# Kernel optimization log

Hardware: AMD Instinct MI355X
Metric: run time of the kernel (lower is better)

## Reference

```python
"""One inference step of a hybrid autoregressive decoder (DEPTH layers) serving a prompt group and a sample group with the same weights.

Layer: adaLN-modulated RMSNorm -> single combined input projection whose columns are partitioned between a Mamba-2 SSD head group (8 heads) and a multi-head latent attention head group (8 heads) -> per-group transforms -> concat over head groups -> one output projection -> gated residual; adaLN-modulated RMSNorm -> squared-ReLU MLP -> gated residual. Final adaLN-modulated RMSNorm.

Inputs:
  x_prompt (BATCH, SEQ, D_MODEL), x_sample (DEC_BATCH, DEC_SEQ, D_MODEL)
  cache_kv_latent (DEPTH, N_PHYS, PAGE_SIZE, KV_RANK)  paged compressed KV latent (post RMSNorm)
  cache_k_rope    (DEPTH, N_PHYS, PAGE_SIZE, QK_ROPE)  paged decoupled rotary key (rotated)
  state_conv (DEPTH, DEC_BATCH, CONV_WIDTH-1, CONV_DIM) last pre-conv x/B/C rows
  state_ssm  (DEPTH, DEC_BATCH, SSD_HEADS, SSD_HEAD_DIM, SSD_STATE)
  page_table (DEC_BATCH, N_PAGES) int32, N_PAGES = PAST_LEN // PAGE_SIZE, N_PHYS = 5 * DEC_BATCH * N_PAGES // 4
  c_prompt (BATCH, D_MODEL), c_sample (DEC_BATCH, D_MODEL), then weights.
Returns the tuple:
  y_prompt (BATCH, SEQ, D_MODEL), y_sample (DEC_BATCH, DEC_SEQ, D_MODEL),
  kv_latent_prompt (DEPTH, BATCH, SEQ, KV_RANK), k_rope_prompt (DEPTH, BATCH, SEQ, QK_ROPE),
  conv_prompt (DEPTH, BATCH, CONV_WIDTH-1, CONV_DIM), ssm_prompt (DEPTH, BATCH, SSD_HEADS, SSD_HEAD_DIM, SSD_STATE),
  kv_latent_sample (DEPTH, DEC_BATCH, DEC_SEQ, KV_RANK), k_rope_sample (DEPTH, DEC_BATCH, DEC_SEQ, QK_ROPE),
  conv_sample (DEPTH, DEC_BATCH, CONV_WIDTH-1, CONV_DIM), ssm_sample (DEPTH, DEC_BATCH, SSD_HEADS, SSD_HEAD_DIM, SSD_STATE)
"""
import math
import jax
import jax.numpy as jnp
from jax import lax

D_MODEL = 1024
BATCH = 2
SEQ = 8192
DEPTH = 1
DEC_BATCH = 128
DEC_SEQ = 4
PAST_LEN = 8192
PAGE_SIZE = 128

SSD_HEADS = 8
SSD_HEAD_DIM = 64
SSD_INNER = SSD_HEADS * SSD_HEAD_DIM
SSD_GROUPS = 2
SSD_STATE = 128
CONV_WIDTH = 4
SSD_CHUNK = 128
CONV_DIM = SSD_INNER + 2 * SSD_GROUPS * SSD_STATE
MLA_HEADS = 8
QK_NOPE = 64
QK_ROPE = 32
V_DIM = 64
KV_RANK = 256
Q_RANK = 384
MLA_INNER = MLA_HEADS * V_DIM
ROPE_THETA = 10000.0
ATTN_SCALE = 1.0 / math.sqrt(QK_NOPE + QK_ROPE)
Q_BLOCK = 128
MIX_WIDTH = SSD_INNER + MLA_INNER
D_FF = 4 * D_MODEL
IN_PROJ_DIM = SSD_INNER + CONV_DIM + SSD_HEADS + Q_RANK + KV_RANK + QK_ROPE
EPS = 1e-6


def rmsnorm(x, g):
    xf = x.astype(jnp.float32)
    y = xf * lax.rsqrt(jnp.mean(xf * xf, axis=-1, keepdims=True) + EPS)
    return (y * g.astype(jnp.float32)).astype(x.dtype)


def modulate(x, g, shift, scale):
    return rmsnorm(x, g) * (1.0 + scale[:, None, :]) + shift[:, None, :]


def rope_tables(pos):
    inv = 1.0 / (ROPE_THETA ** (jnp.arange(0, QK_ROPE, 2, dtype=jnp.float32) / QK_ROPE))
    ang = pos.astype(jnp.float32)[:, None] * inv[None, :]
    return jnp.cos(ang), jnp.sin(ang)


def apply_rope(x, cos, sin):
    x1, x2 = jnp.split(x.astype(jnp.float32), 2, axis=-1)
    return jnp.concatenate([x1 * cos - x2 * sin, x1 * sin + x2 * cos], axis=-1).astype(x.dtype)


def causal_conv(xp, w, b):
    y = lax.conv_general_dilated(xp, w[:, None, :], window_strides=(1,), padding="VALID",
                                 dimension_numbers=("NWC", "WIO", "NWC"), feature_group_count=CONV_DIM)
    return y + b


def ssd_scan(xs, dt, a, bm, cm, h0, chunk):
    """Exact chunked SSD: h_t = exp(dt_t a) h_{t-1} + dt_t x_t B_t^T, y_t = h_t C_t.
    xs (b,L,H,P), dt (b,L,H), a (H), bm/cm (b,L,G,N), h0 (b,H,P,N)."""
    b, L, H, P = xs.shape
    nc = L // chunk
    rep = H // SSD_GROUPS
    f32 = jnp.float32
    xc = xs.astype(f32).reshape(b, nc, chunk, H, P)
    bc = jnp.repeat(bm.astype(f32), rep, axis=2).reshape(b, nc, chunk, H, SSD_STATE)
    cc = jnp.repeat(cm.astype(f32), rep, axis=2).reshape(b, nc, chunk, H, SSD_STATE)
    dtc = dt.reshape(b, nc, chunk, H)
    acs = jnp.cumsum(dtc * a, axis=2)
    seg = acs[:, :, :, None, :] - acs[:, :, None, :, :]
    causal = jnp.tril(jnp.ones((chunk, chunk), bool))[None, None, :, :, None]
    decay = jnp.exp(jnp.where(causal, seg, -jnp.inf))
    scores = jnp.einsum("bcihn,bcjhn->bcijh", cc, bc) * decay * dtc[:, :, None, :, :]
    y_diag = jnp.einsum("bcijh,bcjhp->bcihp", scores, xc)
    to_end = jnp.exp(acs[:, :, -1:, :] - acs) * dtc
    s_chunk = jnp.einsum("bcjhn,bcjhp->bchpn", bc, xc * to_end[..., None])
    chunk_decay = jnp.exp(acs[:, :, -1, :])

    def step(h, inp):
        dec, s = inp
        return dec[:, :, None, None] * h + s, h

    h_fin, h_prev = lax.scan(step, h0.astype(f32),
                             (jnp.moveaxis(chunk_decay, 1, 0), jnp.moveaxis(s_chunk, 1, 0)))
    h_prev = jnp.moveaxis(h_prev, 0, 1)
    y_off = jnp.einsum("bcihn,bchpn->bcihp", cc, h_prev) * jnp.exp(acs)[..., None]
    return (y_diag + y_off).reshape(b, L, H, P), h_fin


def ssd_mixer(z, xbc_pad, dt_raw, h0, lw):
    b, L, _ = z.shape
    xbc = jax.nn.silu(causal_conv(xbc_pad, lw["conv_w"], lw["conv_b"]))
    xs, bm, cm = jnp.split(xbc, [SSD_INNER, SSD_INNER + SSD_GROUPS * SSD_STATE], axis=-1)
    xs = xs.reshape(b, L, SSD_HEADS, SSD_HEAD_DIM)
    bm = bm.reshape(b, L, SSD_GROUPS, SSD_STATE)
    cm = cm.reshape(b, L, SSD_GROUPS, SSD_STATE)
    dt = jax.nn.softplus(dt_raw.astype(jnp.float32) + lw["dt_bias"].astype(jnp.float32))
    a = -jnp.exp(lw["a_log"].astype(jnp.float32))
    chunk = SSD_CHUNK if L % SSD_CHUNK == 0 else L
    y, h_fin = ssd_scan(xs, dt, a, bm, cm, h0, chunk)
    y = y + lw["d_skip"].astype(jnp.float32)[:, None] * xs.astype(jnp.float32)
    y = y.reshape(b, L, SSD_INNER) * jax.nn.silu(z.astype(jnp.float32))
    return rmsnorm(y, lw["norm_ssd_g"]).astype(z.dtype), h_fin.astype(z.dtype)


def mla_project(q_lat, kv_lat, kr_raw, pos, lw):
    b, L, _ = q_lat.shape
    q = (rmsnorm(q_lat, lw["q_norm_g"]) @ lw["w_uq"]).reshape(b, L, MLA_HEADS, QK_NOPE + QK_ROPE)
    q_nope, q_rope = jnp.split(q, [QK_NOPE], axis=-1)
    cos, sin = rope_tables(pos)
    q_rope = apply_rope(q_rope, cos[None, :, None, :], sin[None, :, None, :])
    kr = apply_rope(kr_raw, cos[None], sin[None])
    ckv = rmsnorm(kv_lat, lw["kv_norm_g"])
    q_abs = jnp.einsum("blhd,rhd->blhr", q_nope, lw["w_uk"])
    return q_abs, q_rope, ckv, kr


def mla_attend_prompt(q_abs, q_rope, ckv, kr):
    b, L = q_abs.shape[:2]
    nb = L // Q_BLOCK
    qa = jnp.moveaxis(q_abs.reshape(b, nb, Q_BLOCK, MLA_HEADS, KV_RANK), 1, 0)
    qr = jnp.moveaxis(q_rope.reshape(b, nb, Q_BLOCK, MLA_HEADS, QK_ROPE), 1, 0)
    kpos = jnp.arange(L, dtype=jnp.int32)

    def one_block(args):
        qa_b, qr_b, start = args
        s = jnp.einsum("bqhr,bkr->bhqk", qa_b, ckv) + jnp.einsum("bqhd,bkd->bhqk", qr_b, kr)
        qpos = start + jnp.arange(Q_BLOCK, dtype=jnp.int32)
        s = jnp.where(kpos[None, :] <= qpos[:, None], s.astype(jnp.float32) * ATTN_SCALE, -jnp.inf)
        p = jax.nn.softmax(s, axis=-1).astype(ckv.dtype)
        return jnp.einsum("bhqk,bkr->bqhr", p, ckv)

    o = lax.map(one_block, (qa, qr, jnp.arange(nb, dtype=jnp.int32) * Q_BLOCK))
    return jnp.moveaxis(o, 0, 1).reshape(b, L, MLA_HEADS, KV_RANK)


def mla_attend_sample(q_abs, q_rope, ckv, kr, ckv_past, kr_past):
    t = q_abs.shape[1]
    past = ckv_past.shape[1]
    s_past = jnp.einsum("bqhr,bkr->bhqk", q_abs, ckv_past) + jnp.einsum("bqhd,bkd->bhqk", q_rope, kr_past)
    s_new = jnp.einsum("bqhr,bkr->bhqk", q_abs, ckv) + jnp.einsum("bqhd,bkd->bhqk", q_rope, kr)
    causal = jnp.tril(jnp.ones((t, t), bool))
    s_new = jnp.where(causal, s_new.astype(jnp.float32) * ATTN_SCALE, -jnp.inf)
    s = jnp.concatenate([s_past.astype(jnp.float32) * ATTN_SCALE, s_new], axis=-1)
    p = jax.nn.softmax(s, axis=-1).astype(ckv.dtype)
    return (jnp.einsum("bhqk,bkr->bqhr", p[..., :past], ckv_past)
            + jnp.einsum("bhqk,bkr->bqhr", p[..., past:], ckv))


def mixer(h, pos, conv_prev, h0, ckv_past, kr_past, lw):
    b, L, _ = h.shape
    proj = h @ lw["w_in"]
    c1 = SSD_INNER
    c2 = c1 + CONV_DIM
    c3 = c2 + SSD_HEADS
    c4 = c3 + Q_RANK
    c5 = c4 + KV_RANK
    z, xbc, dt_raw, q_lat, kv_lat, kr_raw = jnp.split(proj, [c1, c2, c3, c4, c5], axis=-1)
    xbc_pad = jnp.concatenate([conv_prev.astype(xbc.dtype), xbc], axis=1)
    new_conv = xbc_pad[:, L:]
    y_ssd, h_fin = ssd_mixer(z, xbc_pad, dt_raw, h0, lw)
    q_abs, q_rope, ckv, kr = mla_project(q_lat, kv_lat, kr_raw, pos, lw)
    if ckv_past is None:
        o_lat = mla_attend_prompt(q_abs, q_rope, ckv, kr)
    else:
        o_lat = mla_attend_sample(q_abs, q_rope, ckv, kr, ckv_past, kr_past)
    o = jnp.einsum("blhr,rhd->blhd", o_lat, lw["w_uv"]).reshape(b, L, MLA_INNER)
    y_attn = rmsnorm(o, lw["norm_attn_g"])
    mix = jnp.concatenate([y_ssd, y_attn], axis=-1) @ lw["w_out"]
    return mix, ckv, kr, new_conv, h_fin


def layer_block(x, c, pos, conv_prev, h0, ckv_past, kr_past, lw):
    ada = jax.nn.silu(c) @ lw["w_ada"] + lw["b_ada"]
    sh1, sc1, g1, sh2, sc2, g2 = jnp.split(ada, 6, axis=-1)
    mix, ckv, kr, new_conv, h_fin = mixer(modulate(x, lw["norm_mix_g"], sh1, sc1), pos,
                                          conv_prev, h0, ckv_past, kr_past, lw)
    x = x + g1[:, None, :] * mix
    u = jax.nn.relu(modulate(x, lw["norm_mlp_g"], sh2, sc2) @ lw["w_up"])
    x = x + g2[:, None, :] * (jnp.square(u) @ lw["w_down"])
    return x, ckv, kr, new_conv, h_fin


def final_norm(x, c, w_ada_final, b_ada_final, norm_final_g):
    ada = jax.nn.silu(c) @ w_ada_final + b_ada_final
    shift, scale = jnp.split(ada, 2, axis=-1)
    return modulate(x, norm_final_g, shift, scale)


def setup_inputs(seed: int = 0) -> dict:
    key = jax.random.key(seed)
    ks = jax.random.split(key, 32)
    f32 = jnp.float32
    n_pages = PAST_LEN // PAGE_SIZE
    n_phys = (DEC_BATCH * n_pages * 5) // 4

    def nrm(k, shape, scale):
        return jax.random.normal(k, shape, f32) * scale

    def gain(k, n):
        return 1.0 + nrm(k, (DEPTH, n), 0.02)

    x_prompt = nrm(ks[0], (BATCH, SEQ, D_MODEL), 1.0)
    x_sample = nrm(ks[1], (DEC_BATCH, DEC_SEQ, D_MODEL), 1.0)
    cache_kv_latent = nrm(ks[2], (DEPTH, n_phys, PAGE_SIZE, KV_RANK), 1.0)
    cache_k_rope = nrm(ks[3], (DEPTH, n_phys, PAGE_SIZE, QK_ROPE), 1.0)
    state_conv = nrm(ks[4], (DEPTH, DEC_BATCH, CONV_WIDTH - 1, CONV_DIM), 1.0)
    state_ssm = nrm(ks[5], (DEPTH, DEC_BATCH, SSD_HEADS, SSD_HEAD_DIM, SSD_STATE), 0.5)
    page_table = jax.random.permutation(ks[6], n_phys)[: DEC_BATCH * n_pages].reshape(DEC_BATCH, n_pages).astype(jnp.int32)
    c_prompt = nrm(ks[7], (BATCH, D_MODEL), 1.0)
    c_sample = nrm(ks[8], (DEC_BATCH, D_MODEL), 1.0)
    w_ada = nrm(ks[9], (DEPTH, D_MODEL, 6 * D_MODEL), 0.5 * D_MODEL ** -0.5)
    b_ada = nrm(ks[10], (DEPTH, 6 * D_MODEL), 0.02)
    norm_mix_g = gain(ks[11], D_MODEL)
    w_in = nrm(ks[12], (DEPTH, D_MODEL, IN_PROJ_DIM), D_MODEL ** -0.5)
    conv_w = nrm(ks[13], (DEPTH, CONV_WIDTH, CONV_DIM), CONV_WIDTH ** -0.5)
    conv_b = nrm(ks[14], (DEPTH, CONV_DIM), 0.02)
    dt0 = jnp.exp(jax.random.uniform(ks[15], (DEPTH, SSD_HEADS), f32, math.log(1e-3), math.log(1e-1)))
    dt_bias = dt0 + jnp.log(-jnp.expm1(-dt0))
    a_log = jnp.log(jax.random.uniform(ks[16], (DEPTH, SSD_HEADS), f32, 1.0, 16.0))
    d_skip = gain(ks[17], SSD_HEADS)
    norm_ssd_g = gain(ks[18], SSD_INNER)
    q_norm_g = gain(ks[19], Q_RANK)
    kv_norm_g = gain(ks[20], KV_RANK)
    w_uq = nrm(ks[21], (DEPTH, Q_RANK, MLA_HEADS * (QK_NOPE + QK_ROPE)), Q_RANK ** -0.5)
    w_uk = nrm(ks[22], (DEPTH, KV_RANK, MLA_HEADS, QK_NOPE), KV_RANK ** -0.5)
    w_uv = nrm(ks[23], (DEPTH, KV_RANK, MLA_HEADS, V_DIM), KV_RANK ** -0.5)
    norm_attn_g = gain(ks[24], MLA_INNER)
    w_out = nrm(ks[25], (DEPTH, MIX_WIDTH, D_MODEL), MIX_WIDTH ** -0.5)
    norm_mlp_g = gain(ks[26], D_MODEL)
    w_up = nrm(ks[27], (DEPTH, D_MODEL, D_FF), D_MODEL ** -0.5)
    w_down = nrm(ks[28], (DEPTH, D_FF, D_MODEL), D_FF ** -0.5)
    w_ada_final = nrm(ks[29], (D_MODEL, 2 * D_MODEL), 0.5 * D_MODEL ** -0.5)
    b_ada_final = nrm(ks[30], (2 * D_MODEL,), 0.02)
    norm_final_g = 1.0 + nrm(ks[31], (D_MODEL,), 0.02)
    return {"x_prompt": x_prompt, "x_sample": x_sample,
            "cache_kv_latent": cache_kv_latent, "cache_k_rope": cache_k_rope,
            "state_conv": state_conv, "state_ssm": state_ssm, "page_table": page_table,
            "c_prompt": c_prompt, "c_sample": c_sample,
            "w_ada": w_ada, "b_ada": b_ada, "norm_mix_g": norm_mix_g, "w_in": w_in,
            "conv_w": conv_w, "conv_b": conv_b, "dt_bias": dt_bias, "a_log": a_log,
            "d_skip": d_skip, "norm_ssd_g": norm_ssd_g, "q_norm_g": q_norm_g,
            "kv_norm_g": kv_norm_g, "w_uq": w_uq, "w_uk": w_uk, "w_uv": w_uv,
            "norm_attn_g": norm_attn_g, "w_out": w_out, "norm_mlp_g": norm_mlp_g,
            "w_up": w_up, "w_down": w_down, "w_ada_final": w_ada_final,
            "b_ada_final": b_ada_final, "norm_final_g": norm_final_g}


def reference(x_prompt, x_sample, cache_kv_latent, cache_k_rope, state_conv, state_ssm, page_table,
              c_prompt, c_sample, w_ada, b_ada, norm_mix_g, w_in, conv_w, conv_b, dt_bias, a_log,
              d_skip, norm_ssd_g, q_norm_g, kv_norm_g, w_uq, w_uk, w_uv, norm_attn_g, w_out,
              norm_mlp_g, w_up, w_down, w_ada_final, b_ada_final, norm_final_g):
    b_p, seq = x_prompt.shape[0], x_prompt.shape[1]
    n_seq = page_table.shape[0]
    past_len = page_table.shape[1] * PAGE_SIZE
    pos_p = jnp.arange(seq, dtype=jnp.int32)
    pos_s = past_len + jnp.arange(x_sample.shape[1], dtype=jnp.int32)
    xp, xs = x_prompt, x_sample
    kvp, krp, cvp, ssp = [], [], [], []
    kvs, krs, cvs, sss = [], [], [], []
    for l in range(DEPTH):
        lw = {"w_ada": w_ada[l], "b_ada": b_ada[l], "norm_mix_g": norm_mix_g[l], "w_in": w_in[l],
              "conv_w": conv_w[l], "conv_b": conv_b[l], "dt_bias": dt_bias[l], "a_log": a_log[l],
              "d_skip": d_skip[l], "norm_ssd_g": norm_ssd_g[l], "q_norm_g": q_norm_g[l],
              "kv_norm_g": kv_norm_g[l], "w_uq": w_uq[l], "w_uk": w_uk[l], "w_uv": w_uv[l],
              "norm_attn_g": norm_attn_g[l], "w_out": w_out[l], "norm_mlp_g": norm_mlp_g[l],
              "w_up": w_up[l], "w_down": w_down[l]}
        conv0 = jnp.zeros((b_p, CONV_WIDTH - 1, CONV_DIM), x_prompt.dtype)
        h0 = jnp.zeros((b_p, SSD_HEADS, SSD_HEAD_DIM, SSD_STATE), jnp.float32)
        xp, ckv, kr, cv, hs = layer_block(xp, c_prompt, pos_p, conv0, h0, None, None, lw)
        kvp.append(ckv)
        krp.append(kr)
        cvp.append(cv)
        ssp.append(hs)
        ckv_past = cache_kv_latent[l, page_table].reshape(n_seq, past_len, KV_RANK)
        kr_past = cache_k_rope[l, page_table].reshape(n_seq, past_len, QK_ROPE)
        xs, ckv, kr, cv, hs = layer_block(xs, c_sample, pos_s, state_conv[l], state_ssm[l],
                                          ckv_past, kr_past, lw)
        kvs.append(ckv)
        krs.append(kr)
        cvs.append(cv)
        sss.append(hs)
    y_prompt = final_norm(xp, c_prompt, w_ada_final, b_ada_final, norm_final_g)
    y_sample = final_norm(xs, c_sample, w_ada_final, b_ada_final, norm_final_g)
    return (y_prompt, y_sample, jnp.stack(kvp), jnp.stack(krp), jnp.stack(cvp), jnp.stack(ssp),
            jnp.stack(kvs), jnp.stack(krs), jnp.stack(cvs), jnp.stack(sss))
```

## Files before the change

### kernel.hip

```cpp
#include <hip/hip_runtime.h>
#include <cstdio>
#include <cstdint>

#ifndef MK_PER_PHASE
#define MK_PER_PHASE 0
#endif
namespace pg8 {
#define PG8_LAS __attribute__((address_space(3)))
typedef unsigned short bf16_t;
typedef short bf16x8 __attribute__((ext_vector_type(8)));
typedef float f32x4 __attribute__((ext_vector_type(4)));
typedef unsigned u32x4 __attribute__((ext_vector_type(4)));
constexpr int BM = 256, BK = 64, HALF = 128, HTB = HALF * BK * 2  , STAGE_BYTES = 8 * HTB, NXCD = 8, WGM = 8;

__host__ __device__ __forceinline__ int lds_byte(int r, int c) { const int st = (r >> 4) * 2 + (c >> 5), rr = r & 15, cc = c & 31, ob = rr * 64 + cc * 2; return st * 1024 + (ob ^ (((ob >> 9) & 1) << 5)); }
__host__ __device__ __forceinline__ void stage_rc(int b, int& R, int& C) { const int st = b / 1024, sb = b % 1024, swz = sb ^ (((sb >> 9) & 1) << 5); R = (st >> 1) * 16 + swz / 64; C = (st & 1) * 32 + (swz % 64) / 2; }
__host__ __device__ __forceinline__ int perm32(int rho) { const int n = rho >> 4, i = rho & 15; return 8 * (i >> 2) + 4 * n + (i & 3); }

struct Unit { int pm, pn; };
struct Gemm { const bf16_t* A; const bf16_t* Bt; int M, N, K; };

struct StaticOrder {
    int nM, nN, nwg, G, c;
    __host__ __device__ void init(int M, int N, int G_, int c_) { nM = M / BM; nN = N / BM; nwg = nM * nN; G = G_; c = c_; }
    __host__ __device__ bool next(int i, Unit& u) const {
        const long L = (long)i * G + c; if (L >= nwg) return false;
        int wgid = (int)L; { const int q = nwg / NXCD, r = nwg % NXCD, xcd = wgid % NXCD, off = wgid / NXCD; wgid = (xcd < r ? xcd * (q + 1) : r * (q + 1) + (xcd - r) * q) + off; }
        const int nig = WGM * nN, gid = wgid / nig, fm = gid * WGM, gsz = (nM - fm) < WGM ? (nM - fm) : WGM;
        u.pm = fm + ((wgid % nig) % gsz); u.pn = (wgid % nig) / gsz; return true;
    }
    __device__ __forceinline__ void a_ready(const Unit&) const {}
    __device__ __forceinline__ void done(const Unit&) const {}
};

__device__ __forceinline__ unsigned cvt_pk_bf16(float lo, float hi) { unsigned r; asm volatile("v_cvt_pk_bf16_f32 %0, %1, %2" : "=v"(r) : "v"(lo), "v"(hi)); return r; }
typedef float f32x2 __attribute__((ext_vector_type(2)));
typedef unsigned u32x2 __attribute__((ext_vector_type(2)));
struct EpiProj {
    static constexpr bool PERM = true, AFTER_DRAIN = false;
    bf16_t* O; float* dtraw;
    __device__ __forceinline__ void operator()(const f32x4 (&acc)[2][2][4][2], const Unit& u, int wr, int wc, int fr, int fq) const {
        const int row0 = u.pm * BM + wr * 64 + fr, col0 = u.pn * BM + wc * 32 + 8 * fq;
#pragma unroll
        for (int ai = 0; ai < 2; ++ai)
#pragma unroll
            for (int m = 0; m < 4; ++m) { const int row = row0 + ai * HALF + m * 16; bf16_t* rowp = O + (size_t)row * 2304 + col0;
#pragma unroll
                for (int bj = 0; bj < 2; ++bj) { const f32x4 v0 = acc[ai][bj][m][0], v1 = acc[ai][bj][m][1];
                    u32x4 w; w.x = cvt_pk_bf16(v0[0], v0[1]); w.y = cvt_pk_bf16(v0[2], v0[3]); w.z = cvt_pk_bf16(v1[0], v1[1]); w.w = cvt_pk_bf16(v1[2], v1[3]);
                    *(u32x4*)(rowp + bj * HALF) = w;
                    if (col0 + bj * HALF == 2208) { *(f32x4*)(dtraw + (size_t)row * 8) = v0; *(f32x4*)(dtraw + (size_t)row * 8 + 4) = v1; } } }
    }
};
struct EpiQ {
    static constexpr bool PERM = false, AFTER_DRAIN = false;
    bf16_t* QP; bf16_t* QSN; bf16_t* QSR; const float* CS; float scl;
    __device__ __forceinline__ void operator()(const f32x4 (&acc)[2][2][4][2], const Unit& u, int wr, int wc, int fr, int fq) const {
        const int row0 = u.pm * BM + wr * 64 + fr;
#pragma unroll
        for (int ai = 0; ai < 2; ++ai)
#pragma unroll
            for (int m = 0; m < 4; ++m) { const int row = row0 + ai * HALF + m * 16; const bool isp = row < 16384; const int b = row >> 13, t = row & 8191, rs = row - 16384, l = rs & 3;
                if (u.pn < 2) {
#pragma unroll
                    for (int bj = 0; bj < 2; ++bj)
#pragma unroll
                        for (int n = 0; n < 2; ++n) { const int col = u.pn * BM + bj * HALF + wc * 32 + n * 16 + 4 * fq, h = col >> 6, d = col & 63; const f32x4 v = acc[ai][bj][m][n];
                            if (isp) { u32x2 w; w.x = cvt_pk_bf16(v[0] * scl, v[1] * scl); w.y = cvt_pk_bf16(v[2] * scl, v[3] * scl); *(u32x2*)(QP + ((size_t)(b * 8 + h) * 8192 + t) * 96 + d) = w; }
                            else { u32x2 w; w.x = cvt_pk_bf16(v[0], v[1]); w.y = cvt_pk_bf16(v[2], v[3]); *(u32x2*)(QSN + (size_t)rs * 512 + col) = w; } }
                } else {
                    const int pos = isp ? t : 8192 + l; const int i0 = 4 * fq;
                    const f32x4 c0 = *(const f32x4*)(CS + ((size_t)pos * 16 + i0) * 2), c1 = *(const f32x4*)(CS + ((size_t)pos * 16 + i0) * 2 + 4);
                    const float cs_[4] = {c0[0], c0[2], c1[0], c1[2]}, sn_[4] = {c0[1], c0[3], c1[1], c1[3]};
#pragma unroll
                    for (int bj = 0; bj < 2; ++bj) { const int h = 4 * bj + wc; const f32x4 x1 = acc[ai][bj][m][0], x2 = acc[ai][bj][m][1]; float o1[4], o2[4];
#pragma unroll
                        for (int j = 0; j < 4; ++j) { o1[j] = (x1[j] * cs_[j] - x2[j] * sn_[j]) * scl; o2[j] = (x1[j] * sn_[j] + x2[j] * cs_[j]) * scl; }
                        u32x2 w1, w2; w1.x = cvt_pk_bf16(o1[0], o1[1]); w1.y = cvt_pk_bf16(o1[2], o1[3]); w2.x = cvt_pk_bf16(o2[0], o2[1]); w2.y = cvt_pk_bf16(o2[2], o2[3]);
                        bf16_t* dst = isp ? QP + ((size_t)(b * 8 + h) * 8192 + t) * 96 + 64 + i0 : QSR + ((size_t)rs * 8 + h) * 32 + i0;
                        *(u32x2*)dst = w1; *(u32x2*)(dst + 16) = w2; }
                } }
    }
};
struct EpiKV {
    static constexpr bool PERM = true, AFTER_DRAIN = false;
    bf16_t* KP; bf16_t* VP;
    __device__ __forceinline__ void operator()(const f32x4 (&acc)[2][2][4][2], const Unit& u, int wr, int wc, int fr, int fq) const {
        const int row0 = u.pm * BM + wr * 64 + fr, col0 = u.pn * BM + wc * 32 + 8 * fq;
#pragma unroll
        for (int ai = 0; ai < 2; ++ai)
#pragma unroll
            for (int m = 0; m < 4; ++m) { const int row = row0 + ai * HALF + m * 16; const int b = row >> 13, t = row & 8191, tile = t >> 6, key = t & 63;
#pragma unroll
                for (int bj = 0; bj < 2; ++bj) { const int col = col0 + bj * HALF; const f32x4 v0 = acc[ai][bj][m][0], v1 = acc[ai][bj][m][1];
                    u32x4 w; w.x = cvt_pk_bf16(v0[0], v0[1]); w.y = cvt_pk_bf16(v0[2], v0[3]); w.z = cvt_pk_bf16(v1[0], v1[1]); w.w = cvt_pk_bf16(v1[2], v1[3]);
                    bf16_t* dst;
                    if (col < 512) { const int h = col >> 6, d = col & 63; dst = KP + ((((size_t)(b * 8 + h)) * 128 + tile) * 12 + (d >> 3)) * 512 + key * 8; }
                    else { const int cc = col - 512, h = cc >> 6, d = cc & 63; dst = VP + ((((size_t)(b * 8 + h)) * 128 + tile) * 2 + (d >> 5)) * 2048 + (key >> 4) * 512 + (key & 15) * 32 + (d & 31); }
                    *(u32x4*)dst = w; } }
    }
};
struct EpiRes {
    static constexpr bool PERM = false, AFTER_DRAIN = false;
    const float* baseP; const float* baseS; float* out; const float* ada; int goff;
    __device__ __forceinline__ void operator()(const f32x4 (&acc)[2][2][4][2], const Unit& u, int wr, int wc, int fr, int fq) const {
        const int row0 = u.pm * BM + wr * 64 + fr;
#pragma unroll
        for (int ai = 0; ai < 2; ++ai)
#pragma unroll
            for (int m = 0; m < 4; ++m) { const int row = row0 + ai * HALF + m * 16; const bool isp = row < 16384;
                const float* brow = isp ? baseP + (size_t)row * 1024 : baseS + (size_t)(row - 16384) * 1024;
                const float* g = ada + (size_t)(isp ? (row >> 13) : 2 + ((row - 16384) >> 2)) * 6144 + goff;
#pragma unroll
                for (int bj = 0; bj < 2; ++bj)
#pragma unroll
                    for (int n = 0; n < 2; ++n) { const int col = u.pn * BM + bj * HALF + wc * 32 + n * 16 + 4 * fq;
                        const f32x4 o = *(const f32x4*)(brow + col) + *(const f32x4*)(g + col) * acc[ai][bj][m][n];
                        *(f32x4*)(out + (size_t)row * 1024 + col) = o; } }
    }
};
struct EpiUp {
    static constexpr bool PERM = true, AFTER_DRAIN = false;
    bf16_t* O;
    __device__ __forceinline__ void operator()(const f32x4 (&acc)[2][2][4][2], const Unit& u, int wr, int wc, int fr, int fq) const {
        const int row0 = u.pm * BM + wr * 64 + fr, col0 = u.pn * BM + wc * 32 + 8 * fq;
#pragma unroll
        for (int ai = 0; ai < 2; ++ai)
#pragma unroll
            for (int m = 0; m < 4; ++m) { bf16_t* rowp = O + (size_t)(row0 + ai * HALF + m * 16) * 4096 + col0;
#pragma unroll
                for (int bj = 0; bj < 2; ++bj) { f32x4 v0 = acc[ai][bj][m][0], v1 = acc[ai][bj][m][1];
#pragma unroll
                    for (int j = 0; j < 4; ++j) { const float a = v0[j] > 0.f ? v0[j] : 0.f, b = v1[j] > 0.f ? v1[j] : 0.f; v0[j] = a * a; v1[j] = b * b; }
                    u32x4 w; w.x = cvt_pk_bf16(v0[0], v0[1]); w.y = cvt_pk_bf16(v0[2], v0[3]); w.z = cvt_pk_bf16(v1[0], v1[1]); w.w = cvt_pk_bf16(v1[2], v1[3]);
                    *(u32x4*)(rowp + bj * HALF) = w; } }
    }
};
template <class Epi, class Sched, bool ALIGN_EPI = false, bool SP2 = false>
__device__ __forceinline__ void gemm_phase(PG8_LAS unsigned char* lds, const Gemm g, const Sched& S, const Epi& E) {
    const int tid = threadIdx.x, wid = __builtin_amdgcn_readfirstlane(tid >> 6), lane = tid & 63, wr = wid >> 2, wc = wid & 3, fr = lane & 15, fq = lane >> 4;
    const int K = g.K, nt = K / BK;
    unsigned voffA[2], voffB[2];
#pragma unroll
    for (int i = 0; i < 2; ++i) { int R, C; stage_rc(tid * 16 + i * 8192, R, C); const int Rb = Epi::PERM ? ((R & ~31) + perm32(R & 31)) : R;
        voffA[i] = (unsigned)(R * K + C) * 2u; voffB[i] = (unsigned)(Rb * K + C) * 2u; }
    const size_t kstep = (size_t)(BK * 2);
    const size_t hstep = (size_t)HALF * K * 2;
    const size_t tstep = 2 * hstep;
    const unsigned ldsw = (unsigned)wid * 1024u;
    const int aoff = lds_byte(wr * 64 + fr, fq * 8), boff = lds_byte(wc * 32 + fr, fq * 8);
#define PG8_SA(b, h) (((b) * 2 + (h)) * HTB)
#define PG8_SB(b, h) ((4 + (b) * 2 + (h)) * HTB)
#define PG8_STAGE(bufoff, gbase, voff) do { _Pragma("unroll") for (int _i = 0; _i < 2; ++_i) \
        __builtin_amdgcn_global_load_lds((const unsigned*)((const char*)(gbase) + (voff)[_i]), (PG8_LAS unsigned*)(lds + (bufoff) + ldsw + _i * 8192), 16, 0, 0); } while (0)
#define PG8_LDA(dst, b, h) do { _Pragma("unroll") for (int m = 0; m < 4; ++m) _Pragma("unroll") for (int k = 0; k < 2; ++k) dst[m][k] = *(const PG8_LAS bf16x8*)(lds + PG8_SA(b, h) + aoff + m * 2048 + k * 1024); } while (0)
#define PG8_LDB(dst, b, h) do { _Pragma("unroll") for (int n = 0; n < 2; ++n) _Pragma("unroll") for (int k = 0; k < 2; ++k) dst[n][k] = *(const PG8_LAS bf16x8*)(lds + PG8_SB(b, h) + boff + n * 2048 + k * 1024); } while (0)
#define PG8_MMA(ai, bj, At, Bt) do { __builtin_amdgcn_s_setprio(1); _Pragma("unroll") for (int m = 0; m < 4; ++m) _Pragma("unroll") for (int n = 0; n < 2; ++n) _Pragma("unroll") for (int k = 0; k < 2; ++k) \
        acc[ai][bj][m][n] = __builtin_amdgcn_mfma_f32_16x16x32_bf16(Bt[n][k], At[m][k], acc[ai][bj][m][n], 0, 0, 0); __builtin_amdgcn_s_setprio(0); } while (0)
#define PG8_WAIT_V(n) asm volatile("s_waitcnt vmcnt(" #n ")" ::: "memory")
#define PG8_WAIT_L(n) asm volatile("s_waitcnt lgkmcnt(" #n ")" ::: "memory")
#define PG8_BAR __builtin_amdgcn_s_barrier()
#define PG8_SCHED __builtin_amdgcn_sched_barrier(0)
    Unit cur, nxt; int ui = 0;
    if (!S.next(0, cur)) return;
    f32x4 acc[2][2][4][2];
#pragma unroll
    for (int a = 0; a < 2; ++a)
#pragma unroll
        for (int b = 0; b < 2; ++b)
#pragma unroll
            for (int m = 0; m < 4; ++m)
#pragma unroll
                for (int n = 0; n < 2; ++n) acc[a][b][m][n] = (f32x4){0.f, 0.f, 0.f, 0.f};
    bf16x8 At[4][2], B0[2][2], B1[2][2];
    const char* cA = (const char*)g.A + (size_t)cur.pm * tstep; const char* cB = (const char*)g.Bt + (size_t)cur.pn * tstep;
    S.a_ready(cur);
    if constexpr (SP2) {
        PG8_STAGE(PG8_SB(0, 0), cB, voffB); PG8_STAGE(PG8_SB(0, 1), cB + hstep, voffB); PG8_STAGE(PG8_SA(0, 0), cA, voffA); PG8_STAGE(PG8_SA(0, 1), cA + hstep, voffA);
        if (wr == 1) PG8_BAR;
        PG8_WAIT_V(2); PG8_BAR;
        PG8_STAGE(PG8_SB(1, 0), cB + kstep, voffB); PG8_STAGE(PG8_SA(1, 0), cA + kstep, voffA); PG8_STAGE(PG8_SB(1, 1), cB + hstep + kstep, voffB);
        PG8_WAIT_V(6); PG8_BAR;
    } else {
        PG8_STAGE(PG8_SB(0, 0), cB, voffB); PG8_STAGE(PG8_SA(0, 0), cA, voffA); PG8_STAGE(PG8_SB(0, 1), cB + hstep, voffB); PG8_STAGE(PG8_SA(0, 1), cA + hstep, voffA);
        if (wr == 1) PG8_BAR;
        PG8_WAIT_V(4); PG8_BAR;
        PG8_STAGE(PG8_SB(1, 0), cB + kstep, voffB); PG8_STAGE(PG8_SA(1, 0), cA + kstep, voffA); PG8_STAGE(PG8_SB(1, 1), cB + hstep + kstep, voffB);
        PG8_WAIT_V(6); PG8_BAR;
    }
    for (;;) {
        const bool has_next = S.next(ui + 1, nxt);
        const char* nA = has_next ? (const char*)g.A + (size_t)nxt.pm * tstep : cA; const char* nB = has_next ? (const char*)g.Bt + (size_t)nxt.pn * tstep : cB;
        for (int t = 0; t < nt; t += 2) {
            const bool last = (t == nt - 2);
            const char* a1 = cA + (size_t)(t + 1) * kstep;
            const char* a2 = last ? nA : cA + (size_t)(t + 2) * kstep; const char* b2 = last ? nB : cB + (size_t)(t + 2) * kstep;
            const char* a3 = a2 + kstep; const char* b3 = b2 + kstep;
            if (last && has_next) S.a_ready(nxt);
            if constexpr (SP2) {
            PG8_LDB(B0, 0, 0); PG8_LDB(B1, 0, 1); PG8_SCHED; PG8_LDA(At, 0, 0); PG8_STAGE(PG8_SA(1, 1), a1 + hstep, voffA);
            PG8_WAIT_V(8); PG8_WAIT_L(0); PG8_BAR; PG8_MMA(0, 0, At, B0); PG8_MMA(0, 1, At, B1); PG8_BAR; PG8_SCHED;
            PG8_LDA(At, 0, 1); PG8_STAGE(PG8_SB(0, 0), b2, voffB); PG8_STAGE(PG8_SB(0, 1), b2 + hstep, voffB); PG8_STAGE(PG8_SA(0, 0), a2, voffA);
            PG8_WAIT_V(8); PG8_WAIT_L(0); PG8_BAR; PG8_MMA(1, 0, At, B0); PG8_MMA(1, 1, At, B1); PG8_BAR; PG8_SCHED;
            PG8_LDB(B0, 1, 0); PG8_LDB(B1, 1, 1); PG8_SCHED; PG8_LDA(At, 1, 0); PG8_STAGE(PG8_SA(0, 1), a2 + hstep, voffA);
            PG8_WAIT_V(8); PG8_WAIT_L(0); PG8_BAR; PG8_MMA(0, 0, At, B0); PG8_MMA(0, 1, At, B1); PG8_BAR; PG8_SCHED;
            PG8_LDA(At, 1, 1); PG8_STAGE(PG8_SB(1, 0), b3, voffB); PG8_STAGE(PG8_SB(1, 1), b3 + hstep, voffB); PG8_STAGE(PG8_SA(1, 0), a3, voffA);
            PG8_WAIT_V(8); PG8_WAIT_L(0); PG8_BAR; PG8_MMA(1, 0, At, B0); PG8_MMA(1, 1, At, B1); PG8_BAR; PG8_SCHED;
            } else {
            PG8_LDB(B0, 0, 0); PG8_SCHED; PG8_LDA(At, 0, 0); PG8_STAGE(PG8_SA(1, 1), a1 + hstep, voffA);
            PG8_WAIT_L(8); PG8_BAR; PG8_WAIT_L(0); PG8_MMA(0, 0, At, B0); PG8_BAR; PG8_SCHED;
            PG8_LDB(B1, 0, 1); PG8_STAGE(PG8_SB(0, 0), b2, voffB);
            PG8_BAR; PG8_WAIT_L(0); PG8_MMA(0, 1, At, B1); PG8_BAR;
            PG8_LDA(At, 0, 1); PG8_STAGE(PG8_SA(0, 0), a2, voffA);
            PG8_BAR; PG8_WAIT_L(0); PG8_MMA(1, 0, At, B0); PG8_BAR; PG8_SCHED;
            PG8_STAGE(PG8_SB(0, 1), b2 + hstep, voffB);
            PG8_WAIT_V(6); PG8_BAR; PG8_MMA(1, 1, At, B1); PG8_BAR;
            PG8_LDB(B0, 1, 0); PG8_SCHED; PG8_LDA(At, 1, 0); PG8_STAGE(PG8_SA(0, 1), a2 + hstep, voffA);
            PG8_WAIT_L(8); PG8_BAR; PG8_WAIT_L(0); PG8_MMA(0, 0, At, B0); PG8_BAR; PG8_SCHED;
            PG8_LDB(B1, 1, 1); PG8_STAGE(PG8_SB(1, 0), b3, voffB);
            PG8_BAR; PG8_WAIT_L(0); PG8_MMA(0, 1, At, B1); PG8_BAR;
            PG8_LDA(At, 1, 1); PG8_STAGE(PG8_SA(1, 0), a3, voffA);
            PG8_BAR; PG8_WAIT_L(0); PG8_MMA(1, 0, At, B0); PG8_BAR; PG8_SCHED;
            PG8_STAGE(PG8_SB(1, 1), b3 + hstep, voffB);
            PG8_WAIT_V(6); PG8_BAR; PG8_MMA(1, 1, At, B1); PG8_BAR;
            }
        }
        if constexpr (ALIGN_EPI) { if (wr == 0) PG8_BAR; }
        if constexpr (!Epi::AFTER_DRAIN) { E(acc, cur, wr, wc, fr, fq); S.done(cur); }
        if (!has_next) break;
#pragma unroll
        for (int a = 0; a < 2; ++a)
#pragma unroll
            for (int b = 0; b < 2; ++b)
#pragma unroll
                for (int m = 0; m < 4; ++m)
#pragma unroll
                    for (int n = 0; n < 2; ++n) acc[a][b][m][n] = (f32x4){0.f, 0.f, 0.f, 0.f};
        cur = nxt; cA = nA; cB = nB; ++ui;
        if constexpr (ALIGN_EPI) { if (wr == 1) PG8_BAR; }
    }
    PG8_WAIT_V(0);
    if constexpr (!ALIGN_EPI) { if (wr == 0) PG8_BAR; }
    PG8_BAR;
    if constexpr (Epi::AFTER_DRAIN) { E.fused(acc, cur, wr, wc, fr, fq, lds, wid, lane); S.done(cur); }
#undef PG8_SA
#undef PG8_SB
#undef PG8_STAGE
#undef PG8_LDA
#undef PG8_LDB
#undef PG8_MMA
#undef PG8_WAIT_V
#undef PG8_WAIT_L
#undef PG8_BAR
#undef PG8_SCHED
}
}
constexpr int DM = 1024, SEQ = 8192, MP = 16384, NSEQ = 128, MS = 512, MT = 16896, NPROJ = 2304, DFF = 4096;
constexpr float EPS = 1e-6f;
constexpr float SCL2 = 0.1472444460259031f;
constexpr size_t MiB = 1u << 20;
constexpr size_t WS_CTL = 0, CTL_ZERO_BYTES = 1 * MiB;
constexpr size_t WS_WIN = 2 * MiB, WS_WUQ = 7 * MiB, WS_WKV = 8 * MiB, WS_WOUT = 9 * MiB, WS_WUP = 11 * MiB, WS_WDOWN = 19 * MiB;
constexpr size_t WS_ADA = 27 * MiB, WS_ADAF = 31 * MiB, WS_CS = 33 * MiB, WS_DTRAW = 35 * MiB, WS_DT = 36 * MiB, WS_QSN = 37 * MiB, WS_QSR = 38 * MiB, WS_KRS = 38 * MiB + 512 * 1024;
constexpr size_t WS_OPART = 39 * MiB, WS_ML = 47 * MiB, WS_H1 = 48 * MiB, WS_PROJ = 82 * MiB, WS_XBC = 158 * MiB, WS_QN = 192 * MiB, WS_CKV = 206 * MiB;
constexpr size_t WS_QP = 216 * MiB, WS_KP = 240 * MiB, WS_VP = 264 * MiB, WS_YSSD = 280 * MiB, WS_OATT = 314 * MiB, WS_AMIX = 332 * MiB, WS_X1 = 366 * MiB, WS_U = 432 * MiB, WS_X2 = 564 * MiB, WS_SCH = 632 * MiB, WS_HP = 664 * MiB, WS_CD = 680 * MiB, WS_EACS = 681 * MiB, WS_END = 682 * MiB;
constexpr int CW_BAR = 4096;
constexpr size_t O_YP = 0, O_YS = 16777216, O_KVP = 17301504, O_KRP = 21495808, O_CVP = 22020096, O_SSP = 22026240, O_KVS = 22157312, O_KRS = 22288384, O_CVS = 22304768, O_SSS = 22697984, O_END = 31086592;
constexpr int PHASE_LDS = 143360, LDSCTL_OFF = PHASE_LDS, MISC_OFF = LDSCTL_OFF + 320, LDS_BYTES = 147456;
constexpr int NWAVES = 8, NPHASE = 13;

#define GAS __attribute__((address_space(1)))
#define LAS __attribute__((address_space(3)))
typedef unsigned short bf16;
typedef unsigned v4u __attribute__((ext_vector_type(4)));
typedef unsigned v2u __attribute__((ext_vector_type(2)));
typedef float f32x4 __attribute__((ext_vector_type(4)));
typedef float f32x16 __attribute__((ext_vector_type(16)));
typedef short bf16x8 __attribute__((ext_vector_type(8)));
typedef short s16x4 __attribute__((ext_vector_type(4)));
#define LDS_WAIT() asm volatile("s_waitcnt lgkmcnt(0)" ::: "memory")
__device__ __forceinline__ unsigned f2bf(float f) { unsigned u = __builtin_bit_cast(unsigned, f); return (u + 0x7fffu + ((u >> 16) & 1u)) >> 16; }
__device__ __forceinline__ unsigned pk2(float lo, float hi) { return f2bf(lo) | (f2bf(hi) << 16); }
__device__ __forceinline__ float bflo(unsigned w) { return __uint_as_float(w << 16); }
__device__ __forceinline__ float bfhi(unsigned w) { return __uint_as_float(w & 0xffff0000u); }
__device__ __forceinline__ float bf2f(bf16 v) { return __uint_as_float((unsigned)v << 16); }
__device__ __forceinline__ float wave_sum(float v) {
#pragma unroll
    for (int o = 1; o < 64; o <<= 1) v += __shfl_xor(v, o);
    return v;
}
__device__ __forceinline__ float siluf(float v) { return v / (1.f + __expf(-v)); }

__constant__ double ROPE_REV[16] = {0.15915494309189535, 0.08949940160889101, 0.050329212104487035, 0.0283021958306234, 0.015915494309189534, 0.008949940160889102, 0.005032921210448704, 0.00283021958306234,
    0.0015915494309189536, 0.0008949940160889102, 0.0005032921210448703, 0.00028302195830623395, 0.00015915494309189535, 8.949940160889102e-05, 5.0329212104487035e-05, 2.8302195830623396e-05};

#define XB_TMO      128
#define XB_XCNT(j)  (256  + 64 * (j))
#define XB_XSUB(j)  (1280 + 64 * (j))
#define XB_XGEN(j)  (2304 + 64 * (j))
#define XB_TOP      3328
#define XB_TOPGEN   3392
#define XCD_BAR_WORDS 3456
#define XB_SPIN_CAP (1u << 18)

__device__ __forceinline__ unsigned xb_ld(unsigned* p)              { return __hip_atomic_load(p, __ATOMIC_RELAXED, __HIP_MEMORY_SCOPE_AGENT); }
__device__ __forceinline__ unsigned xb_add(unsigned* p, unsigned v) { return __hip_atomic_fetch_add(p, v, __ATOMIC_RELAXED, __HIP_MEMORY_SCOPE_AGENT); }
__device__ __forceinline__ unsigned xb_xcc_id() { return (unsigned)__builtin_amdgcn_s_getreg((3 << 11) | 20) & 0xFu; }
#define XB_SPIN(cond, bar) do { unsigned _sp = 0; while (cond) { __builtin_amdgcn_s_sleep(1); \
    if ((++_sp & 255u) == 0u) { if (xb_ld(&(bar)[XB_TMO])) break; if (_sp > XB_SPIN_CAP) { atomicAdd(&(bar)[XB_TMO], 1u); break; } } } } while (0)

struct XcdBarrier {
    unsigned* bar; unsigned x;
    volatile LAS unsigned* st;
};

__device__ __forceinline__ XcdBarrier xcd_barrier_post(unsigned* bar, volatile LAS unsigned* st) {
    XcdBarrier b; b.bar = bar; b.x = xb_xcc_id(); b.st = st;
    if (threadIdx.x == 0) (void)xb_add(&bar[XB_XCNT(b.x)], 1u);
    return b;
}
__device__ __forceinline__ void xcd_barrier_complete(unsigned* bar, unsigned x, unsigned& nloc, unsigned& nx) {
    const unsigned G = gridDim.x * gridDim.y * gridDim.z;
    unsigned sum, cnt, mine, sp = 0u;
    for (;;) {
        sum = 0u; cnt = 0u; mine = 0u;
#pragma unroll
        for (unsigned j = 0; j < 16; ++j) { const unsigned c = xb_ld(&bar[XB_XCNT(j)]); sum += c; cnt += (c > 0u) ? 1u : 0u; mine = (j == x) ? c : mine; }
        if (sum == G) break;
        __builtin_amdgcn_s_sleep(1);
        if ((++sp & 255u) == 0u) { if (xb_ld(&bar[XB_TMO])) break; if (sp > XB_SPIN_CAP) { atomicAdd(&bar[XB_TMO], 1u); break; } }
    }
    nloc = mine > 0u ? mine : 1u; nx = cnt > 0u ? cnt : 1u;
}

__device__ __forceinline__ void xcd_barrier(const XcdBarrier& b) {
    asm volatile("s_waitcnt vmcnt(0)" ::: "memory");
    __syncthreads();
    if (threadIdx.x == 0) {
        unsigned* bar = b.bar;
        __builtin_amdgcn_s_waitcnt(0);
        unsigned nloc = b.st[0], nx = b.st[1];
        if (nloc == 0u) { xcd_barrier_complete(bar, b.x, nloc, nx); b.st[0] = nloc; b.st[1] = nx; }
        const unsigned old = xb_add(&bar[XB_XSUB(b.x)], 1u);
        const unsigned gen = old / nloc;
        if (old + 1u == (gen + 1u) * nloc) {
            __builtin_amdgcn_fence(__ATOMIC_RELEASE, "agent");
            asm volatile("s_waitcnt vmcnt(0)" ::: "memory");
            const unsigned og = xb_add(&bar[XB_TOP], 1u);
            const unsigned tg = og / nx;
            if (og + 1u == (tg + 1u) * nx) xb_add(&bar[XB_TOPGEN], 1u);
            else XB_SPIN(xb_ld(&bar[XB_TOPGEN]) == tg, bar);
            __builtin_amdgcn_fence(__ATOMIC_ACQUIRE, "agent");
            xb_add(&bar[XB_XGEN(b.x)], 1u);
            asm volatile("s_waitcnt vmcnt(0)" ::: "memory");
        } else {
            XB_SPIN(xb_ld(&bar[XB_XGEN(b.x)]) == gen, bar);
            __builtin_amdgcn_fence(__ATOMIC_ACQUIRE, "agent");
            asm volatile("s_waitcnt vmcnt(0)" ::: "memory");
        }
    }
    __syncthreads();
}

struct Args { const void* in[32]; float* out; unsigned char* ws; int ph_lo, ph_hi; };
struct Frame {
    LAS unsigned char* lds;
    volatile LAS unsigned* MISC;
    unsigned* ctl;
    int wave, vcu, G;
    const Args* ap;
    float* out; unsigned char* ws;
    __device__ __forceinline__ const void* inp(int k) const { asm volatile("" : "+s"(k)); return ap->in[k]; }
    __device__ __forceinline__ const float* xp() const { return (const float*)inp(0); }
    __device__ __forceinline__ const float* xs() const { return (const float*)inp(1); }
    __device__ __forceinline__ const float* cache_kv() const { return (const float*)inp(2); }
    __device__ __forceinline__ const float* cache_kr() const { return (const float*)inp(3); }
    __device__ __forceinline__ const float* sconv() const { return (const float*)inp(4); }
    __device__ __forceinline__ const float* sssm() const { return (const float*)inp(5); }
    __device__ __forceinline__ const int* ptab() const { return (const int*)inp(6); }
    __device__ __forceinline__ const float* cprm() const { return (const float*)inp(7); }
    __device__ __forceinline__ const float* csmp() const { return (const float*)inp(8); }
    __device__ __forceinline__ const float* w_ada() const { return (const float*)inp(9); }
    __device__ __forceinline__ const float* b_ada() const { return (const float*)inp(10); }
    __device__ __forceinline__ const float* g_mix() const { return (const float*)inp(11); }
    __device__ __forceinline__ const float* w_in() const { return (const float*)inp(12); }
    __device__ __forceinline__ const float* conv_w() const { return (const float*)inp(13); }
    __device__ __forceinline__ const float* conv_b() const { return (const float*)inp(14); }
    __device__ __forceinline__ const float* dt_bias() const { return (const float*)inp(15); }
    __device__ __forceinline__ const float* a_log() const { return (const float*)inp(16); }
    __device__ __forceinline__ const float* d_skip() const { return (const float*)inp(17); }
    __device__ __forceinline__ const float* g_ssd() const { return (const float*)inp(18); }
    __device__ __forceinline__ const float* g_q() const { return (const float*)inp(19); }
    __device__ __forceinline__ const float* g_kv() const { return (const float*)inp(20); }
    __device__ __forceinline__ const float* w_uq() const { return (const float*)inp(21); }
    __device__ __forceinline__ const float* w_uk() const { return (const float*)inp(22); }
    __device__ __forceinline__ const float* w_uv() const { return (const float*)inp(23); }
    __device__ __forceinline__ const float* g_attn() const { return (const float*)inp(24); }
    __device__ __forceinline__ const float* w_out() const { return (const float*)inp(25); }
    __device__ __forceinline__ const float* g_mlp() const { return (const float*)inp(26); }
    __device__ __forceinline__ const float* w_up() const { return (const float*)inp(27); }
    __device__ __forceinline__ const float* w_down() const { return (const float*)inp(28); }
    __device__ __forceinline__ const float* w_adaf() const { return (const float*)inp(29); }
    __device__ __forceinline__ const float* b_adaf() const { return (const float*)inp(30); }
    __device__ __forceinline__ const float* g_fin() const { return (const float*)inp(31); }
};
#define WSP(T, off) ((T*)(F.ws + (off)))

__device__ __forceinline__ int tid_fresh() { int t = threadIdx.x; asm volatile("" : "+v"(t)); return t; }
__device__ __forceinline__ int crow(int r, int hi) { return (r & 3) + 8 * (r >> 2) + 4 * hi; }
template <int MODE> __device__ __forceinline__ int srccol(int n) {
    if (MODE == 1) { if (n < 1536) return n; if (n < 2208) return n + 8; if (n < 2216) return n - 2208 + 1536; return -1; }
    if (MODE == 2) { return n < 512 ? (n >> 6) * 96 + (n & 63) : ((n - 512) >> 5) * 96 + 64 + ((n - 512) & 31); }
    return n;
}
template <int MODE> __device__ __forceinline__ void transpose_item(const float* W, int K, int Nsrc, bf16* WT, int nblk, LAS float* scr, int item, int lane) {
    const int kb = item / nblk, nb = item % nblk, k0 = 64 * kb, n0 = 32 * nb;
    const int sc = srccol<MODE>(n0 + (lane & 31));
#pragma unroll 8
    for (int i = 0; i < 32; ++i) { const int kk = 2 * i + (lane >> 5); scr[kk * 33 + (lane & 31)] = sc >= 0 ? W[(size_t)(k0 + kk) * Nsrc + sc] : 0.f; }
    LDS_WAIT(); asm volatile("" ::: "memory");
    const int c = lane & 7;
#pragma unroll
    for (int j = 0; j < 4; ++j) { const int n = (lane >> 3) + 8 * j; const LAS float* s = scr + (8 * c) * 33 + n;
        v4u o; o.x = pk2(s[0 * 33], s[1 * 33]); o.y = pk2(s[2 * 33], s[3 * 33]); o.z = pk2(s[4 * 33], s[5 * 33]); o.w = pk2(s[6 * 33], s[7 * 33]);
        *(v4u*)(WT + (size_t)(n0 + n) * K + k0 + 8 * c) = o; }
    LDS_WAIT(); asm volatile("" ::: "memory");
}

__device__ __forceinline__ void p0_prologue(Frame& F) {
    const int tid = tid_fresh(), lane = tid & 63;
    const int gw = F.vcu * NWAVES + F.wave, NGW = F.G * NWAVES;
    {
        constexpr int KST = 2064;
        for (int slab = F.vcu; slab < 256; slab += F.G) {
            const int n0 = slab * 32; const bool fin = n0 >= 6144; const float* W = fin ? F.w_adaf() : F.w_ada(); const int Nw = fin ? 2048 : 6144; const int nb = fin ? n0 - 6144 : n0;
            __syncthreads();
            { const int c = tid & 31, kp = tid >> 5;
#pragma unroll 8
              for (int p = 0; p < 32; ++p) { const int k = 2 * (p * 16 + kp); const float w0 = W[(size_t)k * Nw + nb + c], w1 = W[(size_t)(k + 1) * Nw + nb + c]; *(LAS unsigned*)(F.lds + c * KST + k * 2) = pk2(w0, w1); } }
            __syncthreads();
            if (F.wave < 5) {
                const int r32 = lane & 31, hi = lane >> 5, m = 32 * F.wave + r32;
                const float* cp = m < 2 ? F.cprm() + m * 1024 : F.csmp() + (size_t)(m < 130 ? m - 2 : 0) * 1024; const bool valid = m < 130;
                f32x16 acc = {};
#pragma unroll 4
                for (int d0 = 0; d0 < 64; ++d0) {
                    const f32x4 a0 = *(const f32x4*)(cp + 16 * d0 + 8 * hi), a1 = *(const f32x4*)(cp + 16 * d0 + 8 * hi + 4);
                    v4u w; w.x = pk2(siluf(a0[0]), siluf(a0[1])); w.y = pk2(siluf(a0[2]), siluf(a0[3])); w.z = pk2(siluf(a1[0]), siluf(a1[1])); w.w = pk2(siluf(a1[2]), siluf(a1[3]));
                    if (!valid) w = (v4u){0u, 0u, 0u, 0u};
                    const bf16x8 bq = *(const LAS bf16x8*)(F.lds + r32 * KST + (16 * d0 + 8 * hi) * 2);
                    acc = __builtin_amdgcn_mfma_f32_32x32x16_bf16(__builtin_bit_cast(bf16x8, w), bq, acc, 0, 0, 0);
                }
                const float bias = fin ? F.b_adaf()[nb + r32] : F.b_ada()[nb + r32];
                float* O = fin ? WSP(float, WS_ADAF) : WSP(float, WS_ADA); const int No = fin ? 2048 : 6144;
#pragma unroll
                for (int r = 0; r < 16; ++r) { const int mm = 32 * F.wave + crow(r, hi); if (mm < 130) O[(size_t)mm * No + nb + r32] = acc[r] + bias; }
            }
        }
        __syncthreads();
    }
    {
        LAS float* scr = (LAS float*)(F.lds + F.wave * 16384);
        constexpr int I_IN = 16 * 72, I_UQ = 6 * 24, I_KV = 4 * 32, I_OUT = 16 * 32, I_UP = 16 * 128, I_DN = 64 * 32;
        constexpr int NITEMS = I_IN + I_UQ + I_KV + I_OUT + I_UP + I_DN;
        for (int it = gw; it < NITEMS; it += NGW) {
            int r = it;
            if (r < I_IN) { transpose_item<1>(F.w_in(), 1024, 2216, WSP(bf16, WS_WIN), 72, scr, r, lane); continue; } r -= I_IN;
            if (r < I_UQ) { transpose_item<2>(F.w_uq(), 384, 768, WSP(bf16, WS_WUQ), 24, scr, r, lane); continue; } r -= I_UQ;
            if (r < I_KV) { const int nb = r % 32, kb = r / 32;
                if (nb < 16) transpose_item<0>(F.w_uk(), 256, 512, WSP(bf16, WS_WKV), 16, scr, kb * 16 + nb, lane);
                else transpose_item<0>(F.w_uv(), 256, 512, WSP(bf16, WS_WKV) + 512 * 256, 16, scr, kb * 16 + (nb - 16), lane);
                continue; } r -= I_KV;
            if (r < I_OUT) { transpose_item<0>(F.w_out(), 1024, 1024, WSP(bf16, WS_WOUT), 32, scr, r, lane); continue; } r -= I_OUT;
            if (r < I_UP) { transpose_item<0>(F.w_up(), 1024, 4096, WSP(bf16, WS_WUP), 128, scr, r, lane); continue; } r -= I_UP;
            transpose_item<0>(F.w_down(), 4096, 1024, WSP(bf16, WS_WDOWN), 32, scr, r, lane);
        }
    }
    for (int idx = (F.vcu * 512 + tid); idx < 8196 * 16; idx += F.G * 512) {
        const int pos = idx >> 4, i = idx & 15; double rev = (double)pos * ROPE_REV[i]; rev -= __builtin_rint(rev); const float fr = (float)rev;
        WSP(float, WS_CS)[2 * idx] = __builtin_amdgcn_cosf(fr); WSP(float, WS_CS)[2 * idx + 1] = __builtin_amdgcn_sinf(fr);
    }
}

__device__ __forceinline__ const float* xrow_of(Frame& F, int m) { return m < MP ? F.xp() + (size_t)m * DM : F.xs() + (size_t)(m - MP) * DM; }
__device__ __forceinline__ int arow_of(int m) { return m < MP ? (m >> 13) : 2 + ((m - MP) >> 2); }

template <bool BF16OUT> __device__ __forceinline__ void norm_mod_row(const float* xr_, const float* g, const float* sc, const float* sh, void* orow, int lane) {
    const f32x4* xr = (const f32x4*)xr_ + lane;
    f32x4 v[4]; float s2 = 0.f;
#pragma unroll
    for (int j = 0; j < 4; ++j) { v[j] = xr[64 * j]; s2 += (v[j][0] * v[j][0] + v[j][1] * v[j][1]) + (v[j][2] * v[j][2] + v[j][3] * v[j][3]); }
    const float rstd = 1.f / sqrtf(wave_sum(s2) * (1.f / 1024.f) + EPS);
#pragma unroll
    for (int j = 0; j < 4; ++j) { const f32x4 gg = ((const f32x4*)g)[lane + 64 * j], cc = ((const f32x4*)sc)[lane + 64 * j], hh = ((const f32x4*)sh)[lane + 64 * j];
        f32x4 o;
#pragma unroll
        for (int e = 0; e < 4; ++e) o[e] = v[j][e] * rstd * gg[e] * (1.f + cc[e]) + hh[e];
        if (BF16OUT) { v2u w; w.x = pk2(o[0], o[1]); w.y = pk2(o[2], o[3]); ((v2u*)orow)[lane + 64 * j] = w; }
        else ((f32x4*)orow)[lane + 64 * j] = o; }
}

__device__ __forceinline__ void p3_row(Frame& F, int row, const int lane) {
    const bf16* PROJ = WSP(bf16, WS_PROJ); const bf16* P = PROJ + (size_t)row * NPROJ;
    const bool isp = row < MP; const int b = row >> 13, rs = row - MP, s = rs >> 2, l = rs & 3; const int t = isp ? (row & 8191) : l;
#pragma unroll
    for (int half = 0; half < 2; ++half) {
        const int c0 = half * 512 + 8 * lane;
        float acc[8], cur[8];
        { const f32x4 b0 = *(const f32x4*)(F.conv_b() + c0), b1 = *(const f32x4*)(F.conv_b() + c0 + 4);
#pragma unroll
          for (int e = 0; e < 4; ++e) { acc[e] = b0[e]; acc[4 + e] = b1[e]; } }
#pragma unroll
        for (int j = 0; j < 4; ++j) {
            const int tt = t - 3 + j; float xin[8];
            if (tt >= 0) { const v4u w = *(const v4u*)(PROJ + (size_t)(row - 3 + j) * NPROJ + 512 + c0);
                xin[0] = bflo(w.x); xin[1] = bfhi(w.x); xin[2] = bflo(w.y); xin[3] = bfhi(w.y); xin[4] = bflo(w.z); xin[5] = bfhi(w.z); xin[6] = bflo(w.w); xin[7] = bfhi(w.w); }
            else if (!isp) { const float* sp = F.sconv() + ((size_t)s * 3 + (3 + tt)) * 1024 + c0; const f32x4 a0 = *(const f32x4*)sp, a1 = *(const f32x4*)(sp + 4);
#pragma unroll
                for (int e = 0; e < 4; ++e) { xin[e] = a0[e]; xin[4 + e] = a1[e]; } }
            else {
#pragma unroll
                for (int e = 0; e < 8; ++e) xin[e] = 0.f; }
            const f32x4 w0 = *(const f32x4*)(F.conv_w() + j * 1024 + c0), w1 = *(const f32x4*)(F.conv_w() + j * 1024 + c0 + 4);
#pragma unroll
            for (int e = 0; e < 4; ++e) { acc[e] += w0[e] * xin[e]; acc[4 + e] += w1[e] * xin[4 + e]; }
            if (j == 3) {
#pragma unroll
                for (int e = 0; e < 8; ++e) cur[e] = xin[e]; }
        }
        v4u o; o.x = pk2(siluf(acc[0]), siluf(acc[1])); o.y = pk2(siluf(acc[2]), siluf(acc[3])); o.z = pk2(siluf(acc[4]), siluf(acc[5])); o.w = pk2(siluf(acc[6]), siluf(acc[7]));
        *(v4u*)(WSP(bf16, WS_XBC) + (size_t)row * 1024 + c0) = o;
        float* cdst = nullptr;
        if (isp) { if (t >= SEQ - 3) cdst = F.out + O_CVP + ((size_t)b * 3 + (t - (SEQ - 3))) * 1024 + c0; }
        else { if (l >= 1) cdst = F.out + O_CVS + ((size_t)s * 3 + (l - 1)) * 1024 + c0; }
        if (cdst) { *(f32x4*)cdst = (f32x4){cur[0], cur[1], cur[2], cur[3]}; *(f32x4*)(cdst + 4) = (f32x4){cur[4], cur[5], cur[6], cur[7]}; }
    }
    if (lane < 8) { const float x = WSP(float, WS_DTRAW)[(size_t)row * 8 + lane] + F.dt_bias()[lane]; WSP(float, WS_DT)[(size_t)row * 8 + lane] = x > 20.f ? x : log1pf(__expf(x)); }
    {
        float v[6]; float s2 = 0.f;
#pragma unroll
        for (int j = 0; j < 3; ++j) { const unsigned w = *(const unsigned*)(P + 1536 + 2 * lane + 128 * j); v[2 * j] = bflo(w); v[2 * j + 1] = bfhi(w); s2 += v[2 * j] * v[2 * j] + v[2 * j + 1] * v[2 * j + 1]; }
        const float rstd = 1.f / sqrtf(wave_sum(s2) * (1.f / 384.f) + EPS);
#pragma unroll
        for (int j = 0; j < 3; ++j) { const int c = 2 * lane + 128 * j; *(unsigned*)(WSP(bf16, WS_QN) + (size_t)row * 384 + c) = pk2(v[2 * j] * rstd * F.g_q()[c], v[2 * j + 1] * rstd * F.g_q()[c + 1]); }
    }
    {
        const v2u w = *(const v2u*)(P + 1920 + 4 * lane); float v[4] = {bflo(w.x), bfhi(w.x), bflo(w.y), bfhi(w.y)};
        const float s2 = (v[0] * v[0] + v[1] * v[1]) + (v[2] * v[2] + v[3] * v[3]);
        const float rstd = 1.f / sqrtf(wave_sum(s2) * (1.f / 256.f) + EPS);
        const f32x4 g = *(const f32x4*)(F.g_kv() + 4 * lane); f32x4 o;
#pragma unroll
        for (int e = 0; e < 4; ++e) o[e] = v[e] * rstd * g[e];
        float* od = isp ? F.out + O_KVP + (size_t)row * 256 + 4 * lane : F.out + O_KVS + (size_t)rs * 256 + 4 * lane;
        *(f32x4*)od = o;
        v2u q; q.x = pk2(o[0], o[1]); q.y = pk2(o[2], o[3]); *(v2u*)(WSP(bf16, WS_CKV) + (size_t)row * 256 + 4 * lane) = q;
    }
    if (lane < 32) {
        const int i = lane & 15; const float x1 = bf2f(P[2176 + i]), x2 = bf2f(P[2176 + 16 + i]);
        const int pos = isp ? t : SEQ + l; const float c = WSP(float, WS_CS)[((size_t)pos * 16 + i) * 2], sn = WSP(float, WS_CS)[((size_t)pos * 16 + i) * 2 + 1];
        const float val = lane < 16 ? x1 * c - x2 * sn : x1 * sn + x2 * c;
        if (isp) { F.out[O_KRP + (size_t)row * 32 + lane] = val; const bf16 vb = (bf16)f2bf(val);
#pragma unroll
            for (int h = 0; h < 8; ++h) WSP(bf16, WS_KP)[((((size_t)(b * 8 + h)) * 128 + (t >> 6)) * 12 + 8 + (lane >> 3)) * 512 + (t & 63) * 8 + (lane & 7)] = vb; }
        else { F.out[O_KRS + (size_t)rs * 32 + lane] = val; WSP(bf16, WS_KRS)[(size_t)rs * 32 + lane] = (bf16)f2bf(val); }
    }
}

__device__ __forceinline__ void ssd_sample_unit(Frame& F, int u) {
    const int tid = tid_fresh(); const int s = u >> 3, h = u & 7, g = h >> 2, p = tid >> 3, nq = tid & 7;
    const float a = -__expf(F.a_log()[h]);
    const bf16* XBC = WSP(bf16, WS_XBC); const float* DT = WSP(float, WS_DT); float* Y = WSP(float, WS_YSSD);
    const size_t so = ((size_t)(s * 8 + h) * 64 + p) * 128 + 16 * nq;
    float st[16];
#pragma unroll
    for (int j = 0; j < 4; ++j) { const f32x4 v = *(const f32x4*)(F.sssm() + so + 4 * j); st[4 * j] = v[0]; st[4 * j + 1] = v[1]; st[4 * j + 2] = v[2]; st[4 * j + 3] = v[3]; }
#pragma unroll
    for (int t = 0; t < 4; ++t) {
        const size_t row = (size_t)MP + s * 4 + t; const float dtv = DT[row * 8 + h], xv = bf2f(XBC[row * 1024 + h * 64 + p]);
        const v4u b0 = *(const v4u*)(XBC + row * 1024 + 512 + g * 128 + 16 * nq), b1 = *(const v4u*)(XBC + row * 1024 + 512 + g * 128 + 16 * nq + 8);
        const v4u c0 = *(const v4u*)(XBC + row * 1024 + 768 + g * 128 + 16 * nq), c1 = *(const v4u*)(XBC + row * 1024 + 768 + g * 128 + 16 * nq + 8);
        const unsigned bw[8] = {b0.x, b0.y, b0.z, b0.w, b1.x, b1.y, b1.z, b1.w}, cw[8] = {c0.x, c0.y, c0.z, c0.w, c1.x, c1.y, c1.z, c1.w};
        const float dA = __expf(dtv * a), dx = dtv * xv; float part = 0.f;
#pragma unroll
        for (int j = 0; j < 8; ++j) { st[2 * j] = st[2 * j] * dA + dx * bflo(bw[j]); st[2 * j + 1] = st[2 * j + 1] * dA + dx * bfhi(bw[j]); part += st[2 * j] * bflo(cw[j]) + st[2 * j + 1] * bfhi(cw[j]); }
        part += __shfl_xor(part, 1); part += __shfl_xor(part, 2); part += __shfl_xor(part, 4);
        if (nq == 0) Y[row * 512 + h * 64 + p] = part;
    }
#pragma unroll
    for (int j = 0; j < 4; ++j) *(f32x4*)(F.out + O_SSS + so + 4 * j) = (f32x4){st[4 * j], st[4 * j + 1], st[4 * j + 2], st[4 * j + 3]};
}

__device__ __forceinline__ unsigned cvtpk_s(float lo, float hi) { typedef float f2 __attribute__((ext_vector_type(2))); typedef __bf16 b2 __attribute__((ext_vector_type(2))); f2 v = {lo, hi}; b2 b = __builtin_convertvector(v, b2); return __builtin_bit_cast(unsigned, b); }
__device__ __forceinline__ float rowmax32(const f32x16& p0, const f32x16& p1) {
    float a = fmaxf(p0[0], p1[0]);
#pragma unroll
    for (int r = 1; r < 16; ++r) a = fmaxf(a, fmaxf(p0[r], p1[r]));
    return fmaxf(a, __shfl_xor(a, 32));
}
__device__ __forceinline__ void pv_block(f32x16& o, unsigned vb, bf16x8 pa0, bf16x8 pa1, bf16x8 pa2, bf16x8 pa3) {
    s16x4 lo[4], hi[4];
#pragma unroll
    for (int ks = 0; ks < 4; ++ks) {
        asm volatile("ds_read_b64_tr_b16 %0,%1 offset:%c2" : "=&v"(lo[ks]) : "v"(vb), "i"(ks * 1024) : "memory");
        asm volatile("ds_read_b64_tr_b16 %0,%1 offset:%c2" : "=&v"(hi[ks]) : "v"(vb), "i"(ks * 1024 + 512) : "memory"); }
    asm volatile("s_waitcnt lgkmcnt(0)" ::: "memory"); __builtin_amdgcn_sched_barrier(0);
#define PKV(k) (bf16x8){lo[k][0], lo[k][1], lo[k][2], lo[k][3], hi[k][0], hi[k][1], hi[k][2], hi[k][3]}
    o = __builtin_amdgcn_mfma_f32_32x32x16_bf16(pa0, PKV(0), o, 0, 0, 0);
    o = __builtin_amdgcn_mfma_f32_32x32x16_bf16(pa1, PKV(1), o, 0, 0, 0);
    o = __builtin_amdgcn_mfma_f32_32x32x16_bf16(pa2, PKV(2), o, 0, 0, 0);
    o = __builtin_amdgcn_mfma_f32_32x32x16_bf16(pa3, PKV(3), o, 0, 0, 0);
#undef PKV
}
__device__ __forceinline__ void softmax_step(f32x16& p0, f32x16& p1, float& m, float& l, float& alpha, bf16x8& pa0, bf16x8& pa1, bf16x8& pa2, bf16x8& pa3) {
    const float rm = rowmax32(p0, p1); const float mn = fmaxf(m, rm);
    alpha = __builtin_amdgcn_exp2f(m - mn); m = mn; float sum = 0.f;
#pragma unroll
    for (int r = 0; r < 16; ++r) { p0[r] = __builtin_amdgcn_exp2f(p0[r] - mn); p1[r] = __builtin_amdgcn_exp2f(p1[r] - mn); sum += p0[r] + p1[r]; }
    l = l * alpha + sum;
    v4u w0, w1, w2, w3;
    w0.x = cvtpk_s(p0[0], p0[1]); w0.y = cvtpk_s(p0[2], p0[3]); w0.z = cvtpk_s(p0[4], p0[5]); w0.w = cvtpk_s(p0[6], p0[7]);
    w1.x = cvtpk_s(p0[8], p0[9]); w1.y = cvtpk_s(p0[10], p0[11]); w1.z = cvtpk_s(p0[12], p0[13]); w1.w = cvtpk_s(p0[14], p0[15]);
    w2.x = cvtpk_s(p1[0], p1[1]); w2.y = cvtpk_s(p1[2], p1[3]); w2.z = cvtpk_s(p1[4], p1[5]); w2.w = cvtpk_s(p1[6], p1[7]);
    w3.x = cvtpk_s(p1[8], p1[9]); w3.y = cvtpk_s(p1[10], p1[11]); w3.z = cvtpk_s(p1[12], p1[13]); w3.w = cvtpk_s(p1[14], p1[15]);
    pa0 = __builtin_bit_cast(bf16x8, w0); pa1 = __builtin_bit_cast(bf16x8, w1); pa2 = __builtin_bit_cast(bf16x8, w2); pa3 = __builtin_bit_cast(bf16x8, w3);
}

constexpr int AP_K = 0, AP_V = 24576, AP_WS = 40960;
__device__ __forceinline__ void attn_prompt_unit(Frame& F, int bh, int qb) {
    const int tid = tid_fresh(), lane = tid & 63, wid = F.wave, r32 = lane & 31, hi = lane >> 5;
    const int b = bh >> 3, h = bh & 7, q0 = qb * 256, NT = 4 * (qb + 1), qrel = wid * 32 + r32;
    const bf16* Qw = WSP(bf16, WS_QP) + ((size_t)bh * SEQ + q0 + wid * 32 + r32) * 96 + hi * 8;
    bf16x8 qr[6];
#pragma unroll
    for (int d0 = 0; d0 < 6; ++d0) qr[d0] = *(const bf16x8*)(Qw + d0 * 16);
    const v4u* Kg = (const v4u*)(WSP(bf16, WS_KP) + (size_t)bh * 128 * 6144);
    const v4u* Vg = (const v4u*)(WSP(bf16, WS_VP) + (size_t)bh * 128 * 4096);
    LAS unsigned char* L = F.lds;
    LAS float* wsf = (LAS float*)(L + AP_WS) + wid * 64;
    const unsigned vb0 = (unsigned)(size_t)(L + AP_V) + ((lane >> 4) & 1) * 32 + (lane & 3) * 8 + (4 * hi + ((lane & 15) >> 2)) * 64;
    v4u k0r = Kg[tid], k1r = (tid < 256) ? Kg[512 + tid] : (v4u){0u, 0u, 0u, 0u}, v0r = Vg[tid];
    float m = -1e30f, l = 0.f; f32x16 o0 = {}, o1 = {};
    for (int t = 0; t < NT; ++t) {
        const int buf = t & 1;
        LAS v4u* Kb = (LAS v4u*)(L + AP_K + buf * 12288); LAS v4u* Vb = (LAS v4u*)(L + AP_V + buf * 8192);
        Kb[tid] = k0r; if (tid < 256) Kb[512 + tid] = k1r; Vb[tid] = v0r;
        __syncthreads();
        if (t + 1 < NT) { k0r = Kg[(size_t)(t + 1) * 768 + tid]; if (tid < 256) k1r = Kg[(size_t)(t + 1) * 768 + 512 + tid]; v0r = Vg[(size_t)(t + 1) * 512 + tid]; }
        const int jb = t - (NT - 4);
        if (jb >= 0 && wid * 32 + 31 < 64 * jb) continue;
        const LAS unsigned char* kp = L + AP_K + buf * 12288 + hi * 1024 + r32 * 16;
        f32x16 p0 = {}, p1 = {};
#pragma unroll
        for (int d0 = 0; d0 < 6; ++d0) { const bf16x8 a0 = *(const LAS bf16x8*)(kp + d0 * 2048), a1 = *(const LAS bf16x8*)(kp + d0 * 2048 + 512);
            p0 = __builtin_amdgcn_mfma_f32_32x32x16_bf16(a0, qr[d0], p0, 0, 0, 0); p1 = __builtin_amdgcn_mfma_f32_32x32x16_bf16(a1, qr[d0], p1, 0, 0, 0); }
        if (jb >= 0) {
#pragma unroll
            for (int r = 0; r < 16; ++r) { const int kv = 64 * jb + crow(r, hi); if (kv > qrel) p0[r] = -INFINITY; if (kv + 32 > qrel) p1[r] = -INFINITY; } }
        float alpha; bf16x8 pa0, pa1, pa2, pa3;
        softmax_step(p0, p1, m, l, alpha, pa0, pa1, pa2, pa3);
        if (hi == 0) wsf[r32] = alpha;
        LDS_WAIT();
#pragma unroll
        for (int r = 0; r < 16; ++r) { const float f = wsf[crow(r, hi)]; o0[r] *= f; o1[r] *= f; }
        LDS_WAIT();
        const unsigned vb = vb0 + buf * 8192;
        pv_block(o0, vb, pa0, pa1, pa2, pa3);
        pv_block(o1, vb + 4096, pa0, pa1, pa2, pa3);
    }
    l += __shfl_xor(l, 32);
    if (hi == 0) wsf[32 + r32] = 1.f / l;
    LDS_WAIT();
    bf16* Ow = WSP(bf16, WS_OATT) + ((size_t)b * SEQ + q0 + wid * 32) * 512 + h * 64 + r32;
#pragma unroll
    for (int r = 0; r < 16; ++r) { const int qrow = crow(r, hi); const float f = wsf[32 + qrow]; Ow[(size_t)qrow * 512] = (bf16)f2bf(o0[r] * f); Ow[(size_t)qrow * 512 + 32] = (bf16)f2bf(o1[r] * f); }
    LDS_WAIT();
    __syncthreads();
}

constexpr int AD_KCS = 1040, AD_VDS = 4160, AD_QRS = 592;
constexpr int AD_K = 0, AD_V = 36 * AD_KCS  , AD_Q = AD_V + 8 * AD_VDS  , AD_WS = AD_Q + 32 * AD_QRS  , AD_QN = AD_WS + 8 * 256  ;
__device__ __forceinline__ void attn_decode_unit(Frame& F, int s, int split) {
    const int tid = tid_fresh(), lane = tid & 63, wid = F.wave, r32 = lane & 31, hi = lane >> 5;
    LAS unsigned char* L = F.lds;
    LAS float* wsf = (LAS float*)(L + AD_WS) + wid * 64;
    {
        LAS float* qn = (LAS float*)(L + AD_QN);
        for (int i = tid; i < 2048; i += 512) qn[i] = bf2f(WSP(bf16, WS_QSN)[(size_t)s * 2048 + i]);
        __syncthreads();
        const int r = tid & 255, lh = tid >> 8; const bf16* WK = WSP(bf16, WS_WKV);
        for (int h = 0; h < 8; ++h) { float a0 = 0.f, a1 = 0.f;
#pragma unroll 8
            for (int d = 0; d < 64; ++d) { const float w = bf2f(WK[(size_t)(h * 64 + d) * 256 + r]); a0 += w * qn[(2 * lh) * 512 + h * 64 + d]; a1 += w * qn[(2 * lh + 1) * 512 + h * 64 + d]; }
            *(LAS bf16*)(L + AD_Q + ((2 * lh) * 8 + h) * AD_QRS + r * 2) = (bf16)f2bf(a0 * SCL2); *(LAS bf16*)(L + AD_Q + ((2 * lh + 1) * 8 + h) * AD_QRS + r * 2) = (bf16)f2bf(a1 * SCL2); }
        for (int i = tid; i < 1024; i += 512) { const int row = i >> 5, j = i & 31; *(LAS bf16*)(L + AD_Q + row * AD_QRS + (256 + j) * 2) = WSP(bf16, WS_QSR)[((size_t)s * 32 + row) * 32 + j]; }
        __syncthreads();
    }
    const unsigned vb0 = (unsigned)(size_t)(L + AD_V) + wid * AD_VDS + ((lane >> 4) & 1) * 32 + (lane & 3) * 8 + (4 * hi + ((lane & 15) >> 2)) * 64;
    const LAS unsigned char* kp = L + AD_K + hi * AD_KCS + r32 * 16;
    const LAS unsigned char* qp = L + AD_Q + r32 * AD_QRS + hi * 16;
    float m = -1e30f, l = 0.f; f32x16 o = {};
    const int NTL = 64 + (split == 1 ? 1 : 0);
    f32x4 kreg[8], rreg;
#define AD_LOAD(tile) do { const int pg_ = F.ptab()[s * 64 + split * 32 + ((tile) >> 1)]; const size_t rb_ = (size_t)pg_ * 128 + ((tile) & 1) * 64; \
        _Pragma("unroll") for (int j = 0; j < 8; ++j) { const int g_ = j * 512 + tid; kreg[j] = *(const f32x4*)(F.cache_kv() + (rb_ + (g_ >> 6)) * 256 + (g_ & 63) * 4); } \
        rreg = *(const f32x4*)(F.cache_kr() + (rb_ + (tid >> 3)) * 32 + (tid & 7) * 4); } while (0)
    AD_LOAD(0);
    for (int t = 0; t < NTL; ++t) {
        __syncthreads();
        if (t < 64) {
#pragma unroll
            for (int j = 0; j < 8; ++j) { const int g = j * 512 + tid, key = g >> 6, i = g & 63; v2u w; w.x = pk2(kreg[j][0], kreg[j][1]); w.y = pk2(kreg[j][2], kreg[j][3]);
                *(LAS v2u*)(L + AD_K + (i >> 1) * AD_KCS + key * 16 + (i & 1) * 8) = w;
                *(LAS v2u*)(L + AD_V + (i >> 3) * AD_VDS + (key >> 4) * 1024 + (key & 15) * 64 + (i & 7) * 8) = w; }
            { const int key = tid >> 3, i = tid & 7; v2u w; w.x = pk2(rreg[0], rreg[1]); w.y = pk2(rreg[2], rreg[3]); *(LAS v2u*)(L + AD_K + (32 + (i >> 1)) * AD_KCS + key * 16 + (i & 1) * 8) = w; }
        } else {
#pragma unroll
            for (int j = 0; j < 8; ++j) { const int g = j * 512 + tid, key = g >> 6, i = g & 63; v2u w = {0u, 0u}; if (key < 4) w = *(const v2u*)(WSP(bf16, WS_CKV) + ((size_t)MP + s * 4 + key) * 256 + 4 * i);
                *(LAS v2u*)(L + AD_K + (i >> 1) * AD_KCS + key * 16 + (i & 1) * 8) = w;
                *(LAS v2u*)(L + AD_V + (i >> 3) * AD_VDS + (key >> 4) * 1024 + (key & 15) * 64 + (i & 7) * 8) = w; }
            { const int key = tid >> 3, i = tid & 7; v2u w = {0u, 0u}; if (key < 4) w = *(const v2u*)(WSP(bf16, WS_KRS) + ((size_t)s * 4 + key) * 32 + 4 * i); *(LAS v2u*)(L + AD_K + (32 + (i >> 1)) * AD_KCS + key * 16 + (i & 1) * 8) = w; }
        }
        __syncthreads();
        if (t + 1 < 64) AD_LOAD(t + 1);
        f32x16 p0 = {}, p1 = {};
#pragma unroll 6
        for (int d0 = 0; d0 < 18; ++d0) { const bf16x8 a0 = *(const LAS bf16x8*)(kp + d0 * 2 * AD_KCS), a1 = *(const LAS bf16x8*)(kp + d0 * 2 * AD_KCS + 512), bq = *(const LAS bf16x8*)(qp + d0 * 32);
            p0 = __builtin_amdgcn_mfma_f32_32x32x16_bf16(a0, bq, p0, 0, 0, 0); p1 = __builtin_amdgcn_mfma_f32_32x32x16_bf16(a1, bq, p1, 0, 0, 0); }
        if (t == 64) {
#pragma unroll
            for (int r = 0; r < 16; ++r) { if (crow(r, hi) > (r32 >> 3)) p0[r] = -INFINITY; p1[r] = -INFINITY; } }
        float alpha; bf16x8 pa0, pa1, pa2, pa3;
        softmax_step(p0, p1, m, l, alpha, pa0, pa1, pa2, pa3);
        if (hi == 0) wsf[r32] = alpha;
        LDS_WAIT();
#pragma unroll
        for (int r = 0; r < 16; ++r) o[r] *= wsf[crow(r, hi)];
        LDS_WAIT();
        pv_block(o, vb0, pa0, pa1, pa2, pa3);
    }
#undef AD_LOAD
    l += __shfl_xor(l, 32);
    float* OP = WSP(float, WS_OPART) + ((size_t)(s * 2 + split) * 32) * 256 + wid * 32 + r32;
#pragma unroll
    for (int r = 0; r < 16; ++r) OP[(size_t)crow(r, hi) * 256] = o[r];
    if (wid == 0 && hi == 0) { float* ML = WSP(float, WS_ML) + ((size_t)(s * 2 + split) * 32 + r32) * 2; ML[0] = m; ML[1] = l; }
    __syncthreads();
}

__device__ __forceinline__ void p6_row(Frame& F, int row, const int lane) {
    bf16* A = WSP(bf16, WS_AMIX) + (size_t)row * 1024;
    {
        const float* y = WSP(float, WS_YSSD) + (size_t)row * 512; const bf16* z = WSP(bf16, WS_PROJ) + (size_t)row * NPROJ;
        float v[8]; float s2 = 0.f;
#pragma unroll
        for (int j = 0; j < 2; ++j) { f32x4 yy = *(const f32x4*)(y + 4 * lane + 256 * j); const v2u zz = *(const v2u*)(z + 4 * lane + 256 * j);
            const v2u xx = *(const v2u*)(WSP(bf16, WS_XBC) + (size_t)row * 1024 + 4 * lane + 256 * j); const float Dh = F.d_skip()[(4 * lane + 256 * j) >> 6];
            yy[0] += Dh * bflo(xx.x); yy[1] += Dh * bfhi(xx.x); yy[2] += Dh * bflo(xx.y); yy[3] += Dh * bfhi(xx.y);
            v[4 * j] = yy[0] * siluf(bflo(zz.x)); v[4 * j + 1] = yy[1] * siluf(bfhi(zz.x)); v[4 * j + 2] = yy[2] * siluf(bflo(zz.y)); v[4 * j + 3] = yy[3] * siluf(bfhi(zz.y)); }
#pragma unroll
        for (int e = 0; e < 8; ++e) s2 += v[e] * v[e];
        const float rstd = 1.f / sqrtf(wave_sum(s2) * (1.f / 512.f) + EPS);
#pragma unroll
        for (int j = 0; j < 2; ++j) { const f32x4 g = *(const f32x4*)(F.g_ssd() + 4 * lane + 256 * j); v2u w; w.x = pk2(v[4 * j] * rstd * g[0], v[4 * j + 1] * rstd * g[1]); w.y = pk2(v[4 * j + 2] * rstd * g[2], v[4 * j + 3] * rstd * g[3]);
            *(v2u*)(A + 4 * lane + 256 * j) = w; }
    }
    float v[8];
    { const bf16* o = WSP(bf16, WS_OATT) + (size_t)row * 512;
#pragma unroll
      for (int j = 0; j < 2; ++j) { const v2u w = *(const v2u*)(o + 4 * lane + 256 * j); v[4 * j] = bflo(w.x); v[4 * j + 1] = bfhi(w.x); v[4 * j + 2] = bflo(w.y); v[4 * j + 3] = bfhi(w.y); } }
    float s2 = 0.f;
#pragma unroll
    for (int e = 0; e < 8; ++e) s2 += v[e] * v[e];
    const float rstd = 1.f / sqrtf(wave_sum(s2) * (1.f / 512.f) + EPS);
#pragma unroll
    for (int j = 0; j < 2; ++j) { const f32x4 g = *(const f32x4*)(F.g_attn() + 4 * lane + 256 * j); v2u w; w.x = pk2(v[4 * j] * rstd * g[0], v[4 * j + 1] * rstd * g[1]); w.y = pk2(v[4 * j + 2] * rstd * g[2], v[4 * j + 3] * rstd * g[3]);
        *(v2u*)(A + 512 + 4 * lane + 256 * j) = w; }
}

__device__ __forceinline__ void sample_ov_tile(Frame& F, int tile, const int lane) {
    const int r32 = lane & 31, hi = lane >> 5, rb = tile >> 4, h = (tile >> 1) & 7, cb = tile & 1;
    const int rs = 32 * rb + r32, s = rs >> 2, q = (rs & 3) * 8 + h;
    const float* ml0 = WSP(float, WS_ML) + ((size_t)(s * 2 + 0) * 32 + q) * 2; const float* ml1 = WSP(float, WS_ML) + ((size_t)(s * 2 + 1) * 32 + q) * 2;
    const float m0 = ml0[0], l0 = ml0[1], m1 = ml1[0], l1 = ml1[1], M = fmaxf(m0, m1), e0 = __builtin_amdgcn_exp2f(m0 - M), e1 = __builtin_amdgcn_exp2f(m1 - M), inv = 1.f / (e0 * l0 + e1 * l1), w0 = e0 * inv, w1 = e1 * inv;
    const float* P0 = WSP(float, WS_OPART) + ((size_t)(s * 2 + 0) * 32 + q) * 256 + 8 * hi; const float* P1 = WSP(float, WS_OPART) + ((size_t)(s * 2 + 1) * 32 + q) * 256 + 8 * hi;
    const bf16* Bw = WSP(bf16, WS_WKV) + (size_t)(512 + h * 64 + 32 * cb + r32) * 256 + 8 * hi;
    f32x16 acc = {};
#pragma unroll 4
    for (int d0 = 0; d0 < 16; ++d0) {
        const f32x4 a0 = *(const f32x4*)(P0 + 16 * d0), a1 = *(const f32x4*)(P0 + 16 * d0 + 4), b0 = *(const f32x4*)(P1 + 16 * d0), b1 = *(const f32x4*)(P1 + 16 * d0 + 4);
        v4u w; w.x = pk2(a0[0] * w0 + b0[0] * w1, a0[1] * w0 + b0[1] * w1); w.y = pk2(a0[2] * w0 + b0[2] * w1, a0[3] * w0 + b0[3] * w1);
        w.z = pk2(a1[0] * w0 + b1[0] * w1, a1[1] * w0 + b1[1] * w1); w.w = pk2(a1[2] * w0 + b1[2] * w1, a1[3] * w0 + b1[3] * w1);
        const bf16x8 bq = *(const bf16x8*)(Bw + 16 * d0);
        acc = __builtin_amdgcn_mfma_f32_32x32x16_bf16(__builtin_bit_cast(bf16x8, w), bq, acc, 0, 0, 0);
    }
    bf16* O = WSP(bf16, WS_OATT) + ((size_t)MP + 32 * rb) * 512 + h * 64 + 32 * cb + r32;
#pragma unroll
    for (int r = 0; r < 16; ++r) O[(size_t)crow(r, hi) * 512] = (bf16)f2bf(acc[r]);
}

constexpr int SA_BKS = 2064, SA_BVS = 4112, SA_XVS = 4112;
constexpr int SA_BK = 0, SA_BV = 16 * SA_BKS  , SA_XV = SA_BV + 8 * SA_BVS  , SA_TAB = SA_XV + 16 * SA_XVS  ;
static_assert(SA_TAB + 6144 <= PHASE_LDS, "SSD chunk LDS map");
__device__ __forceinline__ bf16x8 tr_frag(unsigned addr) {
    s16x4 lo, hi;
    asm volatile("ds_read_b64_tr_b16 %0,%1" : "=&v"(lo) : "v"(addr) : "memory");
    asm volatile("ds_read_b64_tr_b16 %0,%1 offset:512" : "=&v"(hi) : "v"(addr) : "memory");
    asm volatile("s_waitcnt lgkmcnt(0)" ::: "memory");
    return (bf16x8){lo[0], lo[1], lo[2], lo[3], hi[0], hi[1], hi[2], hi[3]};
}
__device__ __forceinline__ void ssd_chunk_unit(Frame& F, int u) {
    const int tid = tid_fresh(), lane = tid & 63, wid = F.wave, r32 = lane & 31, hi = lane >> 5;
    const int b = u >> 7, c = (u >> 1) & 63, g = u & 1; const size_t row0 = (size_t)b * SEQ + c * 128;
    LAS unsigned char* L = F.lds; const bf16* XBC = WSP(bf16, WS_XBC);
    LAS float* T_acs = (LAS float*)(L + SA_TAB); LAS float* T_dt = T_acs + 512; LAS float* T_te = T_acs + 1024;
    __syncthreads();
#pragma unroll
    for (int k = 0; k < 4; ++k) { const int q = k * 512 + tid, j = q >> 4, c16 = q & 15; const v4u w = *(const v4u*)(XBC + (row0 + j) * 1024 + 512 + g * 128 + 8 * c16);
        *(LAS v4u*)(L + SA_BK + c16 * SA_BKS + j * 16) = w;
        *(LAS v4u*)(L + SA_BV + ((c16 >> 2) * 2 + (j >> 6)) * SA_BVS + ((j & 63) >> 4) * 1024 + (j & 15) * 64 + (c16 & 3) * 16) = w; }
#pragma unroll
    for (int k = 0; k < 8; ++k) { const int q = k * 512 + tid, j = q >> 5, c32 = q & 31; const v4u w = *(const v4u*)(XBC + (row0 + j) * 1024 + g * 256 + 8 * c32);
        *(LAS v4u*)(L + SA_XV + (((c32 >> 3) * 2 + ((c32 >> 2) & 1)) * 2 + (j >> 6)) * SA_XVS + ((j & 63) >> 4) * 1024 + (j & 15) * 64 + (c32 & 3) * 16) = w; }
    if (wid < 4) {
        const int hh = wid, h = g * 4 + hh; const float a = -__expf(F.a_log()[h]); const float* DT = WSP(float, WS_DT);
        const float d0 = DT[(row0 + 2 * lane) * 8 + h], d1 = DT[(row0 + 2 * lane + 1) * 8 + h];
        const float v0 = d0 * a, v1 = d1 * a, s = v0 + v1; float incl = s;
#pragma unroll
        for (int o = 1; o < 64; o <<= 1) { const float t = __shfl_up(incl, o); if (lane >= o) incl += t; }
        const float a0 = incl - s + v0, a1 = incl, tot = __shfl(incl, 63);
        T_acs[hh * 128 + 2 * lane] = a0; T_acs[hh * 128 + 2 * lane + 1] = a1; T_dt[hh * 128 + 2 * lane] = d0; T_dt[hh * 128 + 2 * lane + 1] = d1;
        T_te[hh * 128 + 2 * lane] = __expf(tot - a0) * d0; T_te[hh * 128 + 2 * lane + 1] = __expf(tot - a1) * d1;
        WSP(float, WS_EACS)[(row0 + 2 * lane) * 8 + h] = __expf(a0); WSP(float, WS_EACS)[(row0 + 2 * lane + 1) * 8 + h] = __expf(a1);
        if (lane == 63) WSP(float, WS_CD)[((size_t)b * 64 + c) * 8 + h] = __expf(incl);
    }
    __syncthreads();
    const int hh = wid >> 1, h = g * 4 + hh;
    const unsigned lanepart = ((lane >> 4) & 1) * 32 + (lane & 3) * 8 + (4 * hi + ((lane & 15) >> 2)) * 64;
    const unsigned lbase = (unsigned)(size_t)L;
#pragma unroll 1
    for (int ibi = 0; ibi < 2; ++ibi) {
        const int ib = (wid & 1) ? (ibi == 0 ? 1 : 2) : (ibi == 0 ? 0 : 3);
        const int i = 32 * ib + r32;
        bf16x8 cq[8];
#pragma unroll
        for (int d0 = 0; d0 < 8; ++d0) cq[d0] = *(const bf16x8*)(XBC + (row0 + i) * 1024 + 768 + g * 128 + 16 * d0 + 8 * hi);
        const float ai = T_acs[hh * 128 + i];
        f32x16 o0 = {}, o1 = {};
        for (int jt = 0; jt <= (ib >> 1); ++jt) {
            const LAS unsigned char* kp = L + SA_BK + hi * SA_BKS + (64 * jt + r32) * 16;
            f32x16 p0 = {}, p1 = {};
#pragma unroll
            for (int d0 = 0; d0 < 8; ++d0) { const bf16x8 a0 = *(const LAS bf16x8*)(kp + d0 * 2 * SA_BKS), a1 = *(const LAS bf16x8*)(kp + d0 * 2 * SA_BKS + 512);
                p0 = __builtin_amdgcn_mfma_f32_32x32x16_bf16(a0, cq[d0], p0, 0, 0, 0); p1 = __builtin_amdgcn_mfma_f32_32x32x16_bf16(a1, cq[d0], p1, 0, 0, 0); }
#pragma unroll
            for (int r = 0; r < 16; ++r) { const int j = 64 * jt + crow(r, hi), j2 = j + 32;
                p0[r] *= (j <= i) ? __expf(ai - T_acs[hh * 128 + j]) * T_dt[hh * 128 + j] : 0.f;
                p1[r] *= (j2 <= i) ? __expf(ai - T_acs[hh * 128 + j2]) * T_dt[hh * 128 + j2] : 0.f; }
            v4u w0, w1, w2, w3;
            w0.x = cvtpk_s(p0[0], p0[1]); w0.y = cvtpk_s(p0[2], p0[3]); w0.z = cvtpk_s(p0[4], p0[5]); w0.w = cvtpk_s(p0[6], p0[7]);
            w1.x = cvtpk_s(p0[8], p0[9]); w1.y = cvtpk_s(p0[10], p0[11]); w1.z = cvtpk_s(p0[12], p0[13]); w1.w = cvtpk_s(p0[14], p0[15]);
            w2.x = cvtpk_s(p1[0], p1[1]); w2.y = cvtpk_s(p1[2], p1[3]); w2.z = cvtpk_s(p1[4], p1[5]); w2.w = cvtpk_s(p1[6], p1[7]);
            w3.x = cvtpk_s(p1[8], p1[9]); w3.y = cvtpk_s(p1[10], p1[11]); w3.z = cvtpk_s(p1[12], p1[13]); w3.w = cvtpk_s(p1[14], p1[15]);
            const bf16x8 pa0 = __builtin_bit_cast(bf16x8, w0), pa1 = __builtin_bit_cast(bf16x8, w1), pa2 = __builtin_bit_cast(bf16x8, w2), pa3 = __builtin_bit_cast(bf16x8, w3);
            const unsigned vb = lbase + SA_XV + ((hh * 2 + 0) * 2 + jt) * SA_XVS + lanepart;
            pv_block(o0, vb, pa0, pa1, pa2, pa3);
            pv_block(o1, vb + 2 * SA_XVS, pa0, pa1, pa2, pa3);
        }
        float* Y = WSP(float, WS_YSSD) + (row0 + 32 * ib) * 512 + h * 64 + r32;
#pragma unroll
        for (int r = 0; r < 16; ++r) { Y[(size_t)crow(r, hi) * 512] = o0[r]; Y[(size_t)crow(r, hi) * 512 + 32] = o1[r]; }
    }
    {
        const int pb = wid & 1;
        f32x16 acc[4] = {};
#pragma unroll 2
        for (int ks = 0; ks < 8; ++ks) { const int jt = ks >> 2, rg = ks & 3, jb = 64 * jt + 16 * rg;
            const bf16x8 xa = tr_frag(lbase + SA_XV + ((hh * 2 + pb) * 2 + jt) * SA_XVS + rg * 1024 + lanepart);
            v4u w; const v4u xw = __builtin_bit_cast(v4u, xa);
            { const f32x4 t0 = *(const LAS f32x4*)(T_te + hh * 128 + jb + 4 * hi), t1 = *(const LAS f32x4*)(T_te + hh * 128 + jb + 8 + 4 * hi);
              w.x = cvtpk_s(bflo(xw.x) * t0[0], bfhi(xw.x) * t0[1]); w.y = cvtpk_s(bflo(xw.y) * t0[2], bfhi(xw.y) * t0[3]);
              w.z = cvtpk_s(bflo(xw.z) * t1[0], bfhi(xw.z) * t1[1]); w.w = cvtpk_s(bflo(xw.w) * t1[2], bfhi(xw.w) * t1[3]); }
            const bf16x8 af = __builtin_bit_cast(bf16x8, w);
#pragma unroll
            for (int nb = 0; nb < 4; ++nb) { const bf16x8 bfr = tr_frag(lbase + SA_BV + (nb * 2 + jt) * SA_BVS + rg * 1024 + lanepart);
                acc[nb] = __builtin_amdgcn_mfma_f32_32x32x16_bf16(af, bfr, acc[nb], 0, 0, 0); }
        }
        float* S = WSP(float, WS_SCH) + ((((size_t)b * 64 + c) * 8 + h) * 64 + 32 * pb) * 128 + r32;
#pragma unroll
        for (int nb = 0; nb < 4; ++nb)
#pragma unroll
            for (int r = 0; r < 16; ++r) S[(size_t)crow(r, hi) * 128 + 32 * nb] = acc[nb][r];
    }
}
__device__ __forceinline__ void ssd_scan(Frame& F) {
    const int tid = tid_fresh();
    const float* SCH = WSP(float, WS_SCH); const float* CD = WSP(float, WS_CD); bf16* HP = WSP(bf16, WS_HP);
    for (int e = F.vcu * 512 + tid; e < 131072; e += F.G * 512) {
        const int b = e >> 16, h = (e >> 13) & 7, pn = e & 8191;
        float H = 0.f;
        for (int c0 = 0; c0 < 64; c0 += 8) {
            float sv[8], dv[8];
#pragma unroll
            for (int k = 0; k < 8; ++k) { const size_t ci = ((size_t)b * 64 + c0 + k) * 8 + h; sv[k] = SCH[ci * 8192 + pn]; dv[k] = CD[ci]; }
#pragma unroll
            for (int k = 0; k < 8; ++k) { const size_t ci = ((size_t)b * 64 + c0 + k) * 8 + h; HP[ci * 8192 + pn] = (bf16)f2bf(H); H = dv[k] * H + sv[k]; }
        }
        F.out[O_SSP + ((size_t)(b * 8 + h)) * 8192 + pn] = H;
    }
}
__device__ __forceinline__ void ssd_off_unit(Frame& F, int u) {
    const int lane = tid_fresh() & 63, wid = F.wave, r32 = lane & 31, hi = lane >> 5;
    const int b = u >> 7, c = (u >> 1) & 63, g = u & 1; const size_t row0 = (size_t)b * SEQ + c * 128;
    if (c == 0) return;
    const bf16* XBC = WSP(bf16, WS_XBC); const int hh = wid >> 1, h = g * 4 + hh;
    const bf16* HPh = WSP(bf16, WS_HP) + (((size_t)b * 64 + c) * 8 + h) * 8192;
    const float* EA = WSP(float, WS_EACS);
#pragma unroll 1
    for (int ibi = 0; ibi < 2; ++ibi) {
        const int ib = (wid & 1) * 2 + ibi, i = 32 * ib + r32;
        bf16x8 ca[8];
#pragma unroll
        for (int d0 = 0; d0 < 8; ++d0) ca[d0] = *(const bf16x8*)(XBC + (row0 + i) * 1024 + 768 + g * 128 + 16 * d0 + 8 * hi);
        float ea[16];
#pragma unroll
        for (int r = 0; r < 16; ++r) ea[r] = EA[(row0 + 32 * ib + crow(r, hi)) * 8 + h];
#pragma unroll
        for (int pb = 0; pb < 2; ++pb) {
            f32x16 acc = {};
#pragma unroll
            for (int d0 = 0; d0 < 8; ++d0) { const bf16x8 bq = *(const bf16x8*)(HPh + (size_t)(32 * pb + r32) * 128 + 16 * d0 + 8 * hi); acc = __builtin_amdgcn_mfma_f32_32x32x16_bf16(ca[d0], bq, acc, 0, 0, 0); }
            float* Y = WSP(float, WS_YSSD) + (row0 + 32 * ib) * 512 + h * 64 + 32 * pb + r32;
#pragma unroll
            for (int r = 0; r < 16; ++r) Y[(size_t)crow(r, hi) * 512] += ea[r] * acc[r];
        }
    }
}


#ifndef PROBE
#define PROBE (-1)
#endif
#define GWDEF const int gw = F.vcu * NWAVES + F.wave, NGW = F.G * NWAVES
__device__ __forceinline__ void ph0(Frame& F) { p0_prologue(F); }
__device__ __forceinline__ void ph1(Frame& F) { GWDEF; const float* ADA = WSP(float, WS_ADA); const int lane = tid_fresh() & 63;
    for (int m = gw; m < MT; m += NGW) { const float* a = ADA + (size_t)arow_of(m) * 6144; norm_mod_row<true>(xrow_of(F, m), F.g_mix(), a + 1024, a, WSP(bf16, WS_H1) + (size_t)m * 1024, lane); } }
__device__ __forceinline__ void ph2(Frame& F) { pg8::Gemm g{WSP(bf16, WS_H1), WSP(bf16, WS_WIN), MT, NPROJ, 1024}; pg8::StaticOrder S; S.init(MT, NPROJ, F.G, (int)blockIdx.x);
    pg8::EpiProj E{WSP(bf16, WS_PROJ), WSP(float, WS_DTRAW)};
    pg8::gemm_phase<pg8::EpiProj, pg8::StaticOrder, true, true>(F.lds, g, S, E); }
__device__ __forceinline__ void ph3(Frame& F) { GWDEF; const int lane = tid_fresh() & 63; for (int m = gw; m < MT; m += NGW) p3_row(F, m, lane); }
__device__ __forceinline__ void ph4_gemms(Frame& F) {
    { int Kk = 256; asm volatile("" : "+s"(Kk)); pg8::Gemm g{WSP(bf16, WS_CKV), WSP(bf16, WS_WKV), MP, 1024, Kk}; pg8::StaticOrder S; S.init(MP, 1024, F.G, (int)blockIdx.x);
      pg8::EpiKV E{WSP(bf16, WS_KP), WSP(bf16, WS_VP)};
      pg8::gemm_phase<pg8::EpiKV, pg8::StaticOrder, true, true>(F.lds, g, S, E); }
    __syncthreads();
    { int Kq = 384; asm volatile("" : "+s"(Kq)); pg8::Gemm g{WSP(bf16, WS_QN), WSP(bf16, WS_WUQ), MT, 768, Kq}; pg8::StaticOrder S; S.init(MT, 768, F.G, (int)blockIdx.x);
      pg8::EpiQ E{WSP(bf16, WS_QP), WSP(bf16, WS_QSN), WSP(bf16, WS_QSR), WSP(float, WS_CS), SCL2};
      pg8::gemm_phase<pg8::EpiQ, pg8::StaticOrder, true, true>(F.lds, g, S, E); } }
__device__ __forceinline__ void ph4_ssd(Frame& F) { for (int u = F.vcu; u < 256; u += F.G) ssd_chunk_unit(F, u); }
__device__ __forceinline__ void ph4(Frame& F) { ph4_gemms(F); if (PROBE == 25) ph4_gemms(F); ph4_ssd(F); if (PROBE == 26) ph4_ssd(F); }
__device__ __forceinline__ void ph5_a(Frame& F) { ssd_scan(F); for (int u = F.vcu; u < 1024; u += F.G) ssd_sample_unit(F, u); __syncthreads(); }
__device__ __forceinline__ void ph5_dec(Frame& F) { for (int u = F.vcu; u < 256; u += F.G) attn_decode_unit(F, u >> 1, u & 1); }
__device__ __forceinline__ void ph5_att(Frame& F) { for (int v = F.vcu; v < 256; v += F.G) { attn_prompt_unit(F, v >> 4, v & 15); attn_prompt_unit(F, v >> 4, 31 - (v & 15)); } }
__device__ __forceinline__ void ph5(Frame& F) { ph5_a(F); if (PROBE == 20) ph5_a(F); ph5_dec(F); if (PROBE == 21) ph5_dec(F); ph5_att(F); if (PROBE == 22) ph5_att(F); }
__device__ __forceinline__ void ph6(Frame& F) { { GWDEF; const int lane = tid_fresh() & 63; for (int t = gw; t < 256; t += NGW) sample_ov_tile(F, t, lane); }
    for (int u = F.vcu; u < 256; u += F.G) ssd_off_unit(F, u); }
__device__ __forceinline__ void ph7(Frame& F) { GWDEF; const int lane = tid_fresh() & 63; for (int m = gw; m < MT; m += NGW) p6_row(F, m, lane); }
__device__ __forceinline__ void ph8(Frame& F) { pg8::Gemm g{WSP(bf16, WS_AMIX), WSP(bf16, WS_WOUT), MT, 1024, 1024}; pg8::StaticOrder S; S.init(MT, 1024, F.G, (int)blockIdx.x);
    pg8::EpiRes E{F.xp(), F.xs(), WSP(float, WS_X1), WSP(float, WS_ADA), 2048};
    pg8::gemm_phase<pg8::EpiRes, pg8::StaticOrder, true, true>(F.lds, g, S, E); }
__device__ __forceinline__ void ph9(Frame& F) { GWDEF; const float* ADA = WSP(float, WS_ADA); const int lane = tid_fresh() & 63;
    for (int m = gw; m < MT; m += NGW) { const float* a = ADA + (size_t)arow_of(m) * 6144; norm_mod_row<true>(WSP(float, WS_X1) + (size_t)m * 1024, F.g_mlp(), a + 4096, a + 3072, WSP(bf16, WS_H1) + (size_t)m * 1024, lane); } }
__device__ __forceinline__ void ph10(Frame& F) { pg8::Gemm g{WSP(bf16, WS_H1), WSP(bf16, WS_WUP), MT, DFF, 1024}; pg8::StaticOrder S; S.init(MT, DFF, F.G, (int)blockIdx.x);
    pg8::EpiUp E{WSP(bf16, WS_U)};
    pg8::gemm_phase<pg8::EpiUp, pg8::StaticOrder, true, true>(F.lds, g, S, E); }
__device__ __forceinline__ void ph11(Frame& F) { pg8::Gemm g{WSP(bf16, WS_U), WSP(bf16, WS_WDOWN), MT, 1024, DFF}; pg8::StaticOrder S; S.init(MT, 1024, F.G, (int)blockIdx.x);
    pg8::EpiRes E{WSP(float, WS_X1), WSP(float, WS_X1) + (size_t)MP * 1024, WSP(float, WS_X2), WSP(float, WS_ADA), 5120};
    pg8::gemm_phase<pg8::EpiRes, pg8::StaticOrder, true, true>(F.lds, g, S, E); }
__device__ __forceinline__ void ph12(Frame& F) { GWDEF; const int lane = tid_fresh() & 63; const float* AF = WSP(float, WS_ADAF);
    for (int m = gw; m < MT; m += NGW) { const float* a = AF + (size_t)arow_of(m) * 2048; float* o = m < MP ? F.out + O_YP + (size_t)m * 1024 : F.out + O_YS + (size_t)(m - MP) * 1024;
        norm_mod_row<false>(WSP(float, WS_X2) + (size_t)m * 1024, F.g_fin(), a + 1024, a, o, lane); } }

__global__ void __launch_bounds__(NWAVES * 64, 2) hymba_fwd(Args args) {
    extern __shared__ __attribute__((aligned(16))) unsigned char lds[];
    Frame F;
    F.lds = (LAS unsigned char*)lds;
    F.MISC = (volatile LAS unsigned*)(F.lds + MISC_OFF);
    F.wave = __builtin_amdgcn_readfirstlane((int)threadIdx.x >> 6);
    F.G = gridDim.x; { const int bx = blockIdx.x; F.vcu = (F.G % 8 == 0) ? (bx % 8) * (F.G / 8) + bx / 8 : bx; }
    F.ws = args.ws; F.out = args.out; F.ctl = (unsigned*)(args.ws + WS_CTL);
    F.ap = &args;
    for (int u = threadIdx.x; u < (LDS_BYTES - LDSCTL_OFF) / 4; u += NWAVES * 64) ((LAS unsigned*)(F.lds + LDSCTL_OFF))[u] = 0u;
    __syncthreads();
    XcdBarrier bar; bar.bar = F.ctl + CW_BAR; bar.x = 0; bar.st = nullptr;
#if !MK_PER_PHASE
    bar = xcd_barrier_post(F.ctl + CW_BAR, F.MISC + 8);
#endif
    const int lo = args.ph_lo, hi = args.ph_hi;
#define IN(k) (lo <= (k) && (k) < hi)
#if MK_PER_PHASE
#define SEAM(k) do { } while (0)
#else
#define SEAM(k) do { if (IN(k) && IN((k) + 1)) xcd_barrier(bar); } while (0)
#endif
#ifndef PROBE
#define PROBE (-1)
#endif
#define RUN(k, call) do { if (IN(k)) { call; if (PROBE == (k)) { xcd_barrier(bar); call; } } } while (0)
    RUN(0, ph0(F));  SEAM(0);
    RUN(1, ph1(F));  SEAM(1);
    RUN(2, ph2(F));  SEAM(2);
    RUN(3, ph3(F));  SEAM(3);
    RUN(4, ph4(F));  SEAM(4);
    RUN(5, ph5(F));  SEAM(5);
    RUN(6, ph6(F));  SEAM(6);
    RUN(7, ph7(F));  SEAM(7);
    RUN(8, ph8(F));  SEAM(8);
    RUN(9, ph9(F));  SEAM(9);
    RUN(10, ph10(F)); SEAM(10);
    RUN(11, ph11(F)); SEAM(11);
    RUN(12, ph12(F));
#undef RUN
#undef IN
#undef SEAM
}

extern "C" void kernel_launch(void* const* d_in, const int* in_sizes, int n_in, void* d_out, int out_size, void* d_ws, size_t ws_size, hipStream_t stream) {
    static int grid = 0;
    if (grid == 0) {
        if (n_in != 32 || (size_t)out_size != O_END || ws_size < WS_END) { fprintf(stderr, "kernel_launch: unexpected shapes (n_in %d, out %d, ws %zu); nothing launched\n", n_in, out_size, ws_size); grid = -1; return; }
        int dev = 0, cus = 0, per_cu = 0;
        if (hipGetDevice(&dev) != hipSuccess || hipDeviceGetAttribute(&cus, hipDeviceAttributeMultiprocessorCount, dev) != hipSuccess) { fprintf(stderr, "kernel_launch: device query failed\n"); grid = -1; return; }
        if (hipFuncSetAttribute((const void*)hymba_fwd, hipFuncAttributeMaxDynamicSharedMemorySize, LDS_BYTES) != hipSuccess) { fprintf(stderr, "kernel_launch: hipFuncSetAttribute failed\n"); grid = -1; return; }
        if (hipOccupancyMaxActiveBlocksPerMultiprocessor(&per_cu, (const void*)hymba_fwd, NWAVES * 64, LDS_BYTES) != hipSuccess || per_cu < 1) fprintf(stderr, "kernel_launch: note: occupancy query reports %d workgroups per CU\n", per_cu);
        (void)hipGetLastError();
        grid = cus;
    }
    if (grid < 0) return;
    if (hipMemsetAsync((char*)d_ws + WS_CTL, 0, CTL_ZERO_BYTES, stream) != hipSuccess) { fprintf(stderr, "kernel_launch: memset failed\n"); return; }
    Args a{};
    for (int i = 0; i < 32; ++i) a.in[i] = d_in[i];
    a.out = (float*)d_out; a.ws = (unsigned char*)d_ws;
#if MK_PER_PHASE
    for (int p = 0; p < NPHASE; ++p) { a.ph_lo = p; a.ph_hi = p + 1; hipLaunchKernelGGL(hymba_fwd, dim3(grid), dim3(NWAVES * 64), LDS_BYTES, stream, a); }
#else
    a.ph_lo = 0; a.ph_hi = NPHASE;
    hipLaunchKernelGGL(hymba_fwd, dim3(grid), dim3(NWAVES * 64), LDS_BYTES, stream, a);
#endif
    const hipError_t le = hipPeekAtLastError();
    if (le != hipSuccess) fprintf(stderr, "kernel_launch: launch failed: %s\n", hipGetErrorName(le));
}
```

Before: 1.531 ms.

## Merge decode and prompt attention, split sample GEMMs, batch norm rows

Adds a merged attention round that handles paged decode attention and causal prompt attention in the same work units, replacing the two separate loops. The sample-side rows are taken out of the big 256-row tiled GEMMs and run through a small split-K MFMA path, so the 512 decode rows no longer pad whole large tiles. RMSNorm phases now process four rows per wave to overlap loads, and the prologue weight transposes use a per-workgroup LDS atomic work counter. Softmax rowmax uses permlane32 swap and packed exp. This adds considerably more code and a new LDS layout, which raises the risk of register or LDS pressure.

```diff
diff --git a/kernel.hip b/kernel.hip
--- a/kernel.hip
+++ b/kernel.hip
@@ -432,6 +432,8 @@
     const int gw = F.vcu * NWAVES + F.wave, NGW = F.G * NWAVES;
     {
         constexpr int KST = 2064;
+        if (tid == 0) *(LAS unsigned*)(F.lds + 139264) = 0u;
+        __syncthreads();
         for (int slab = F.vcu; slab < 256; slab += F.G) {
             const int n0 = slab * 32; const bool fin = n0 >= 6144; const float* W = fin ? F.w_adaf() : F.w_ada(); const int Nw = fin ? 2048 : 6144; const int nb = fin ? n0 - 6144 : n0;
             __syncthreads();
@@ -457,13 +459,15 @@
                 for (int r = 0; r < 16; ++r) { const int mm = 32 * F.wave + crow(r, hi); if (mm < 130) O[(size_t)mm * No + nb + r32] = acc[r] + bias; }
             }
         }
-        __syncthreads();
     }
     {
-        LAS float* scr = (LAS float*)(F.lds + F.wave * 16384);
+        LAS float* scr = (LAS float*)(F.lds + 67584 + F.wave * 8448);
         constexpr int I_IN = 16 * 72, I_UQ = 6 * 24, I_KV = 4 * 32, I_OUT = 16 * 32, I_UP = 16 * 128, I_DN = 64 * 32;
         constexpr int NITEMS = I_IN + I_UQ + I_KV + I_OUT + I_UP + I_DN;
-        for (int it = gw; it < NITEMS; it += NGW) {
+        LAS unsigned* ctr = (LAS unsigned*)(F.lds + 139264);
+        for (;;) {
+            unsigned k_ = 0; if (lane == 0) k_ = __hip_atomic_fetch_add(ctr, 1u, __ATOMIC_RELAXED, __HIP_MEMORY_SCOPE_WORKGROUP); k_ = (unsigned)__builtin_amdgcn_readfirstlane((int)k_);
+            const int it = F.vcu + (int)k_ * F.G; if (it >= NITEMS) break;
             int r = it;
             if (r < I_IN) { transpose_item<1>(F.w_in(), 1024, 2216, WSP(bf16, WS_WIN), 72, scr, r, lane); continue; } r -= I_IN;
             if (r < I_UQ) { transpose_item<2>(F.w_uq(), 384, 768, WSP(bf16, WS_WUQ), 24, scr, r, lane); continue; } r -= I_UQ;
@@ -500,6 +504,32 @@
         else ((f32x4*)orow)[lane + 64 * j] = o; }
 }
 
+template <bool BF16OUT, class RowFn> __device__ __forceinline__ void norm_mod_rows4(const RowFn& rf, const float* g, int m0, int stride, int lane) {
+    f32x4 v[4][4]; float s2[4];
+#pragma unroll
+    for (int i = 0; i < 4; ++i) { const f32x4* xr = (const f32x4*)rf.x(m0 + i * stride) + lane;
+#pragma unroll
+        for (int j = 0; j < 4; ++j) v[i][j] = xr[64 * j]; }
+#pragma unroll
+    for (int i = 0; i < 4; ++i) { float a = 0.f;
+#pragma unroll
+        for (int j = 0; j < 4; ++j) a += (v[i][j][0] * v[i][j][0] + v[i][j][1] * v[i][j][1]) + (v[i][j][2] * v[i][j][2] + v[i][j][3] * v[i][j][3]);
+        s2[i] = a; }
+#pragma unroll
+    for (int o = 1; o < 64; o <<= 1) {
+#pragma unroll
+        for (int i = 0; i < 4; ++i) s2[i] += __shfl_xor(s2[i], o); }
+#pragma unroll
+    for (int i = 0; i < 4; ++i) { const int m = m0 + i * stride; const float rstd = 1.f / sqrtf(s2[i] * (1.f / 1024.f) + EPS); const float* sc = rf.sc(m); const float* sh = rf.sh(m); void* orow = rf.o(m);
+#pragma unroll
+        for (int j = 0; j < 4; ++j) { const f32x4 gg = ((const f32x4*)g)[lane + 64 * j], cc = ((const f32x4*)sc)[lane + 64 * j], hh = ((const f32x4*)sh)[lane + 64 * j];
+            f32x4 o;
+#pragma unroll
+            for (int e = 0; e < 4; ++e) o[e] = v[i][j][e] * rstd * gg[e] * (1.f + cc[e]) + hh[e];
+            if (BF16OUT) { v2u w; w.x = pk2(o[0], o[1]); w.y = pk2(o[2], o[3]); ((v2u*)orow)[lane + 64 * j] = w; }
+            else ((f32x4*)orow)[lane + 64 * j] = o; } }
+}
+
 __device__ __forceinline__ void p3_row(Frame& F, int row, const int lane) {
     const bf16* PROJ = WSP(bf16, WS_PROJ); const bf16* P = PROJ + (size_t)row * NPROJ;
     const bool isp = row < MP; const int b = row >> 13, rs = row - MP, s = rs >> 2, l = rs & 3; const int t = isp ? (row & 8191) : l;
@@ -592,10 +622,11 @@
 
 __device__ __forceinline__ unsigned cvtpk_s(float lo, float hi) { typedef float f2 __attribute__((ext_vector_type(2))); typedef __bf16 b2 __attribute__((ext_vector_type(2))); f2 v = {lo, hi}; b2 b = __builtin_convertvector(v, b2); return __builtin_bit_cast(unsigned, b); }
 __device__ __forceinline__ float rowmax32(const f32x16& p0, const f32x16& p1) {
-    float a = fmaxf(p0[0], p1[0]);
-#pragma unroll
-    for (int r = 1; r < 16; ++r) a = fmaxf(a, fmaxf(p0[r], p1[r]));
-    return fmaxf(a, __shfl_xor(a, 32));
+    float a = __builtin_fmaxf(__builtin_fmaxf(p0[0], p0[1]), p1[0]), b = __builtin_fmaxf(__builtin_fmaxf(p0[2], p0[3]), p1[1]); a = __builtin_fmaxf(__builtin_fmaxf(a, p1[2]), p1[3]);
+#pragma unroll
+    for (int r = 4; r < 16; r += 4) { a = __builtin_fmaxf(__builtin_fmaxf(a, p0[r]), p0[r + 1]); b = __builtin_fmaxf(__builtin_fmaxf(b, p0[r + 2]), p0[r + 3]); a = __builtin_fmaxf(__builtin_fmaxf(a, p1[r]), p1[r + 1]); b = __builtin_fmaxf(__builtin_fmaxf(b, p1[r + 2]), p1[r + 3]); }
+    a = __builtin_fmaxf(a, b);
+    { auto rr = __builtin_amdgcn_permlane32_swap(__float_as_uint(a), __float_as_uint(a), false, false); return fmaxf(__uint_as_float(rr[0]), __uint_as_float(rr[1])); }
 }
 __device__ __forceinline__ void pv_block(f32x16& o, unsigned vb, bf16x8 pa0, bf16x8 pa1, bf16x8 pa2, bf16x8 pa3) {
     s16x4 lo[4], hi[4];
@@ -613,10 +644,14 @@
 }
 __device__ __forceinline__ void softmax_step(f32x16& p0, f32x16& p1, float& m, float& l, float& alpha, bf16x8& pa0, bf16x8& pa1, bf16x8& pa2, bf16x8& pa3) {
     const float rm = rowmax32(p0, p1); const float mn = fmaxf(m, rm);
-    alpha = __builtin_amdgcn_exp2f(m - mn); m = mn; float sum = 0.f;
-#pragma unroll
-    for (int r = 0; r < 16; ++r) { p0[r] = __builtin_amdgcn_exp2f(p0[r] - mn); p1[r] = __builtin_amdgcn_exp2f(p1[r] - mn); sum += p0[r] + p1[r]; }
-    l = l * alpha + sum;
+    alpha = __builtin_amdgcn_exp2f(m - mn); m = mn;
+    typedef float f32x2_ __attribute__((ext_vector_type(2)));
+    const f32x2_ mn2 = {mn, mn}; f32x2_ acc2 = {0.f, 0.f};
+#pragma unroll
+    for (int r = 0; r < 16; r += 2) { f32x2_ d0 = (f32x2_){p0[r], p0[r + 1]} - mn2, d1 = (f32x2_){p1[r], p1[r + 1]} - mn2;
+        d0.x = __builtin_amdgcn_exp2f(d0.x); d0.y = __builtin_amdgcn_exp2f(d0.y); d1.x = __builtin_amdgcn_exp2f(d1.x); d1.y = __builtin_amdgcn_exp2f(d1.y);
+        acc2 += d0; acc2 += d1; p0[r] = d0.x; p0[r + 1] = d0.y; p1[r] = d1.x; p1[r + 1] = d1.y; }
+    l = l * alpha + (acc2.x + acc2.y);
     v4u w0, w1, w2, w3;
     w0.x = cvtpk_s(p0[0], p0[1]); w0.y = cvtpk_s(p0[2], p0[3]); w0.z = cvtpk_s(p0[4], p0[5]); w0.w = cvtpk_s(p0[6], p0[7]);
     w1.x = cvtpk_s(p0[8], p0[9]); w1.y = cvtpk_s(p0[10], p0[11]); w1.z = cvtpk_s(p0[12], p0[13]); w1.w = cvtpk_s(p0[14], p0[15]);
@@ -936,14 +971,259 @@
     }
 }
 
+struct SEpiRes { const float* base; float* out; const float* ada; int goff;
+    __device__ __forceinline__ void operator()(int rs, int col, float v) const { out[(size_t)(MP + rs) * 1024 + col] = base[(size_t)rs * 1024 + col] + ada[(size_t)(2 + (rs >> 2)) * 6144 + goff + col] * v; } };
+struct SEpiUp { bf16* U;
+    __device__ __forceinline__ void operator()(int rs, int col, float v) const { const float a = v > 0.f ? v : 0.f; U[(size_t)(MP + rs) * 4096 + col] = (bf16)f2bf(a * a); } };
+template <int KS, class EPI> __device__ __forceinline__ void sgemm_sample(Frame& F, const bf16* A, const bf16* Bt, int N, int K, const EPI& epi) {
+    const int lane = tid_fresh() & 63, r32 = lane & 31, hi = lane >> 5, wid = F.wave;
+    constexpr int TPB = 8 / KS;
+    const int T = 16 * (N >> 5), kchunk = K / KS;
+    LAS float* red = (LAS float*)F.lds;
+    for (int base = F.vcu * TPB; base < T; base += F.G * TPB) {
+        const int tile = base + wid / KS, ks = wid % KS; const bool live = tile < T;
+        const int mb = tile & 15, nbk = tile >> 4;
+        f32x16 acc = {};
+        if (live) {
+            const bf16* Ap = A + (size_t)(32 * mb + r32) * K + ks * kchunk + 8 * hi; const bf16* Bp = Bt + (size_t)(32 * nbk + r32) * K + ks * kchunk + 8 * hi;
+#pragma unroll 8
+            for (int k0 = 0; k0 < kchunk; k0 += 16) { const bf16x8 a = *(const bf16x8*)(Ap + k0), bq = *(const bf16x8*)(Bp + k0); acc = __builtin_amdgcn_mfma_f32_32x32x16_bf16(a, bq, acc, 0, 0, 0); }
+        }
+        if (KS > 1) {
+            __syncthreads();
+            if (ks != 0) {
+#pragma unroll
+                for (int r = 0; r < 16; ++r) red[(wid * 16 + r) * 64 + lane] = acc[r]; }
+            __syncthreads();
+            if (ks == 0) {
+#pragma unroll
+                for (int q = 1; q < KS; ++q)
+#pragma unroll
+                    for (int r = 0; r < 16; ++r) acc[r] += red[((wid + q) * 16 + r) * 64 + lane]; }
+        }
+        if (live && ks == 0) {
+#pragma unroll
+            for (int r = 0; r < 16; ++r) epi(32 * mb + crow(r, hi), 32 * nbk + r32, acc[r]); }
+    }
+    if (KS > 1) __syncthreads();
+}
+
+constexpr int MG_AK = 0, MG_AV = 24576, MG_AWS = 40960, MG_IMG = 43008, MG_ROPE = 32768, MG_RCS = 1040, MG_IMGSZ = MG_ROPE + 4 * MG_RCS  , MG_Q = MG_IMG + 2 * MG_IMGSZ  ,
+              MG_P = MG_Q + 32 * AD_QRS  , MG_PMAX = MG_P + 4096, MG_ALPHA = MG_PMAX + 256, MG_MBUF = MG_ALPHA + 128, MG_PGS = MG_MBUF + 128, MG_NEWK = MG_PGS + 128, MG_END = MG_NEWK + 4 * 576;
+static_assert(MG_END <= PHASE_LDS && MG_IMGSZ % 16 == 0 && MG_Q % 16 == 0 && MG_P % 16 == 0, "merged attention LDS map");
+__device__ __forceinline__ unsigned dimg_off(unsigned row, unsigned ch) { const unsigned f = ((row & 3u) << 2) | ((row >> 2) & 3u); return 512u * row + 16u * ((ch & 16u) | ((ch ^ f) & 15u)); }
+struct DecRegs { f32x4 k[4]; f32x4 r; };
+__device__ __forceinline__ void dec_issue(LAS unsigned char* L, const float* ck, const float* cr, int x, int tid, DecRegs& R) {
+    asm volatile("" : "+v"(tid));
+    const int pg = ((const LAS int*)(L + MG_PGS))[x >> 2]; const size_t rb = (size_t)pg * 128 + (x & 3) * 32;
+#pragma unroll
+    for (int q = 0; q < 4; ++q) { const int g = q * 512 + tid; const float* a = ck + (rb + (g >> 6)) * 256 + (g & 63) * 4; asm volatile("global_load_dwordx4 %0, %1, off nt" : "=&v"(R.k[q]) : "v"(a) : "memory"); }
+    { const float* a = cr + (rb + ((tid & 255) >> 3)) * 32 + (tid & 7) * 4; asm volatile("global_load_dwordx4 %0, %1, off nt" : "=&v"(R.r) : "v"(a) : "memory"); }
+}
+__device__ __forceinline__ void dec_write(const LAS unsigned char* nk, LAS unsigned char* img, int x, int tid, const DecRegs& R) {
+    asm volatile("" : "+v"(tid));
+    const int k0 = 32 * (x & 1);
+    if (x < 128) {
+#pragma unroll
+        for (int q = 0; q < 4; ++q) { const int g = q * 512 + tid, key = k0 + (g >> 6), i = g & 63; v2u w; w.x = pk2(R.k[q][0], R.k[q][1]); w.y = pk2(R.k[q][2], R.k[q][3]);
+            *(LAS v2u*)(img + dimg_off(key, i >> 1) + (i & 1) * 8) = w; }
+        if (tid < 256) { const int key = k0 + (tid >> 3), i = tid & 7; v2u w; w.x = pk2(R.r[0], R.r[1]); w.y = pk2(R.r[2], R.r[3]); *(LAS v2u*)(img + MG_ROPE + (i >> 1) * MG_RCS + key * 16 + (i & 1) * 8) = w; }
+    } else {
+#pragma unroll
+        for (int q = 0; q < 4; ++q) { const int g = q * 512 + tid, key = k0 + (g >> 6), i = g & 63; v2u w = {0u, 0u}; if (key < 4) w = *(const LAS v2u*)(nk + key * 576 + 8 * i);
+            *(LAS v2u*)(img + dimg_off(key, i >> 1) + (i & 1) * 8) = w; }
+        if (tid < 256) { const int key = k0 + (tid >> 3), i = tid & 7; v2u w = {0u, 0u}; if (key < 4) w = *(const LAS v2u*)(nk + key * 576 + 512 + 8 * i); *(LAS v2u*)(img + MG_ROPE + (i >> 1) * MG_RCS + key * 16 + (i & 1) * 8) = w; }
+    }
+}
+__device__ __forceinline__ void dec_qk_softmax(LAS unsigned char* L, const LAS unsigned char* img, int lane, bool newkeys) {
+    asm volatile("" : "+v"(lane));
+    const int r32 = lane & 31, hi = lane >> 5;
+    const LAS unsigned char* qp = L + MG_Q + r32 * AD_QRS + hi * 16;
+    const unsigned fk = ((r32 & 3u) << 2) | ((r32 >> 2) & 3u);
+    const LAS unsigned char* krow = img + 512 * r32;
+    f32x16 p0 = {}, p1 = {};
+#pragma unroll 2
+    for (int d0 = 0; d0 < 16; ++d0) { const unsigned ch = 2 * d0 + hi, co = 16u * ((ch & 16u) | ((ch ^ fk) & 15u));
+        const bf16x8 a0 = *(const LAS bf16x8*)(krow + co), a1 = *(const LAS bf16x8*)(krow + 16384 + co), bq = *(const LAS bf16x8*)(qp + d0 * 32);
+        p0 = __builtin_amdgcn_mfma_f32_32x32x16_bf16(a0, bq, p0, 0, 0, 0); p1 = __builtin_amdgcn_mfma_f32_32x32x16_bf16(a1, bq, p1, 0, 0, 0); }
+#pragma unroll
+    for (int d0 = 16; d0 < 18; ++d0) { const LAS unsigned char* rp = img + MG_ROPE + (2 * (d0 - 16) + hi) * MG_RCS + r32 * 16;
+        const bf16x8 a0 = *(const LAS bf16x8*)rp, a1 = *(const LAS bf16x8*)(rp + 512), bq = *(const LAS bf16x8*)(qp + d0 * 32);
+        p0 = __builtin_amdgcn_mfma_f32_32x32x16_bf16(a0, bq, p0, 0, 0, 0); p1 = __builtin_amdgcn_mfma_f32_32x32x16_bf16(a1, bq, p1, 0, 0, 0); }
+    if (newkeys) {
+#pragma unroll
+        for (int r = 0; r < 16; ++r) { if (crow(r, hi) > (r32 >> 3)) p0[r] = -INFINITY; p1[r] = -INFINITY; } }
+    LAS float* mb = (LAS float*)(L + MG_MBUF);
+    const float rm = rowmax32(p0, p1), mo = mb[r32], mn = fmaxf(mo, rm);
+    if (hi == 0) { ((LAS float*)(L + MG_ALPHA))[r32] = __builtin_amdgcn_exp2f(mo - mn); mb[r32] = mn; }
+#pragma unroll
+    for (int r = 0; r < 16; ++r) { p0[r] = __builtin_amdgcn_exp2f(p0[r] - mn); p1[r] = __builtin_amdgcn_exp2f(p1[r] - mn); }
+    v4u w0, w1, w2, w3;
+    w0.x = cvtpk_s(p0[0], p0[1]); w0.y = cvtpk_s(p0[2], p0[3]); w0.z = cvtpk_s(p0[4], p0[5]); w0.w = cvtpk_s(p0[6], p0[7]);
+    w1.x = cvtpk_s(p0[8], p0[9]); w1.y = cvtpk_s(p0[10], p0[11]); w1.z = cvtpk_s(p0[12], p0[13]); w1.w = cvtpk_s(p0[14], p0[15]);
+    w2.x = cvtpk_s(p1[0], p1[1]); w2.y = cvtpk_s(p1[2], p1[3]); w2.z = cvtpk_s(p1[4], p1[5]); w2.w = cvtpk_s(p1[6], p1[7]);
+    w3.x = cvtpk_s(p1[8], p1[9]); w3.y = cvtpk_s(p1[10], p1[11]); w3.z = cvtpk_s(p1[12], p1[13]); w3.w = cvtpk_s(p1[14], p1[15]);
+    *(LAS v4u*)(L + MG_P + 0 * 1024 + lane * 16) = w0; *(LAS v4u*)(L + MG_P + 1 * 1024 + lane * 16) = w1; *(LAS v4u*)(L + MG_P + 2 * 1024 + lane * 16) = w2; *(LAS v4u*)(L + MG_P + 3 * 1024 + lane * 16) = w3;
+}
+__device__ __forceinline__ void dec_pv(LAS unsigned char* L, const LAS unsigned char* img, int lane, int wid, float& l, f32x16& o) {
+    asm volatile("" : "+v"(lane));
+    const int r32 = lane & 31, hi = lane >> 5;
+    const LAS float* al = (const LAS float*)(L + MG_ALPHA);
+    v4u pw[4];
+#pragma unroll
+    for (int ks = 0; ks < 4; ++ks) pw[ks] = *(const LAS v4u*)(L + MG_P + ks * 1024 + lane * 16);
+    const unsigned blk = (lane >> 4) & 1, q = (lane & 15) >> 2, p = lane & 3;
+    const unsigned ch = 4 * wid + 2 * blk + (p >> 1);
+    const unsigned a_t0 = (unsigned)(size_t)img + dimg_off(4 * hi + q, ch) + 8 * (p & 1), a_t1 = (unsigned)(size_t)img + dimg_off(4 * hi + 8 + q, ch) + 8 * (p & 1);
+    s16x4 lo[4], hh[4];
+#pragma unroll
+    for (int ks = 0; ks < 4; ++ks) {
+        asm volatile("ds_read_b64_tr_b16 %0,%1 offset:%c2" : "=&v"(lo[ks]) : "v"(a_t0), "i"(ks * 8192) : "memory");
+        asm volatile("ds_read_b64_tr_b16 %0,%1 offset:%c2" : "=&v"(hh[ks]) : "v"(a_t1), "i"(ks * 8192) : "memory"); }
+    const float aq = al[r32];
+#pragma unroll
+    for (int r = 0; r < 16; ++r) o[r] *= al[crow(r, hi)];
+    float sum = 0.f;
+#pragma unroll
+    for (int ks = 0; ks < 4; ++ks) sum += (bflo(pw[ks].x) + bfhi(pw[ks].x)) + (bflo(pw[ks].y) + bfhi(pw[ks].y)) + (bflo(pw[ks].z) + bfhi(pw[ks].z)) + (bflo(pw[ks].w) + bfhi(pw[ks].w));
+    sum += __shfl_xor(sum, 32);
+    l = l * aq + sum;
+    asm volatile("s_waitcnt lgkmcnt(0)" ::: "memory"); __builtin_amdgcn_sched_barrier(0);
+#define PKV(k) (bf16x8){lo[k][0], lo[k][1], lo[k][2], lo[k][3], hh[k][0], hh[k][1], hh[k][2], hh[k][3]}
+    o = __builtin_amdgcn_mfma_f32_32x32x16_bf16(__builtin_bit_cast(bf16x8, pw[0]), PKV(0), o, 0, 0, 0);
+    o = __builtin_amdgcn_mfma_f32_32x32x16_bf16(__builtin_bit_cast(bf16x8, pw[1]), PKV(1), o, 0, 0, 0);
+    o = __builtin_amdgcn_mfma_f32_32x32x16_bf16(__builtin_bit_cast(bf16x8, pw[2]), PKV(2), o, 0, 0, 0);
+    o = __builtin_amdgcn_mfma_f32_32x32x16_bf16(__builtin_bit_cast(bf16x8, pw[3]), PKV(3), o, 0, 0, 0);
+#undef PKV
+}
+__device__ __forceinline__ void glds16(const void* gsrc, unsigned lds_dst) { unsigned keep;
+    asm volatile("s_mov_b32 %0, m0\n\ts_mov_b32 m0, %2\n\ts_nop 0\n\tglobal_load_lds_dwordx4 %1, off\n\ts_mov_b32 m0, %0" : "=&s"(keep) : "v"(gsrc), "s"(lds_dst) : "memory"); }
+__device__ __forceinline__ void att_tile(LAS unsigned char* L, int buf, int jb, int lane, int wid, const bf16x8 (&qr)[6], float& m, float& l, f32x16& o0, f32x16& o1) {
+    asm volatile("" : "+v"(lane));
+    const int r32 = lane & 31, hi = lane >> 5, qrel = wid * 32 + r32;
+    if (jb >= 0 && wid * 32 + 31 < 64 * jb) return;
+    LAS float* wsf = (LAS float*)(L + MG_AWS) + wid * 64;
+    const LAS unsigned char* kp = L + MG_AK + buf * 12288 + hi * 1024 + r32 * 16;
+    f32x16 p0 = {}, p1 = {};
+#pragma unroll
+    for (int d0 = 0; d0 < 6; ++d0) { const bf16x8 a0 = *(const LAS bf16x8*)(kp + d0 * 2048), a1 = *(const LAS bf16x8*)(kp + d0 * 2048 + 512);
+        p0 = __builtin_amdgcn_mfma_f32_32x32x16_bf16(a0, qr[d0], p0, 0, 0, 0); p1 = __builtin_amdgcn_mfma_f32_32x32x16_bf16(a1, qr[d0], p1, 0, 0, 0); }
+    if (jb >= 0) {
+#pragma unroll
+        for (int r = 0; r < 16; ++r) { const int kv = 64 * jb + crow(r, hi); if (kv > qrel) p0[r] = -INFINITY; if (kv + 32 > qrel) p1[r] = -INFINITY; } }
+    float alpha; bf16x8 pa0, pa1, pa2, pa3;
+    softmax_step(p0, p1, m, l, alpha, pa0, pa1, pa2, pa3);
+    if (__any(alpha != 1.f)) {
+        if (hi == 0) wsf[r32] = alpha;
+        LDS_WAIT();
+#pragma unroll
+        for (int r = 0; r < 16; ++r) { const float f = wsf[crow(r, hi)]; o0[r] *= f; o1[r] *= f; }
+        LDS_WAIT();
+    }
+    const unsigned vb = (unsigned)(size_t)(L + MG_AV) + buf * 8192 + ((lane >> 4) & 1) * 32 + (lane & 3) * 8 + (4 * hi + ((lane & 15) >> 2)) * 64;
+    pv_block(o0, vb, pa0, pa1, pa2, pa3);
+    pv_block(o1, vb + 4096, pa0, pa1, pa2, pa3);
+}
+#define DEC_PRE(g, RR) do { if ((MODE & 2) && !(MODE & 16) && (g) < 2 * NST) dec_write(L + MG_NEWK, L + MG_IMG + (((g) >> 1) & 1) * MG_IMGSZ, (g), tid, RR); } while (0)
+#define DEC_POST(g, RR) do { const int j_ = (g) >> 1; \
+        if (!(MODE & 4)) {} else if ((g) & 1) { if (j_ < NST && wid == (j_ & 7)) dec_qk_softmax(L, L + MG_IMG + (j_ & 1) * MG_IMGSZ, lane, j_ == 64); } \
+        else if (j_ >= 1 && j_ - 1 < NST) dec_pv(L, L + MG_IMG + ((j_ - 1) & 1) * MG_IMGSZ, lane, wid, ld, od); } while (0)
+template <int MODE> __device__ __forceinline__ void p5_merged_round(Frame& F, int v) {
+    const int tid = tid_fresh(), lane = tid & 63, wid = F.wave, r32 = lane & 31, hi = lane >> 5;
+    LAS unsigned char* L = F.lds;
+    const int s = v >> 1, split = v & 1, NST = 64 + (split == 1 ? 1 : 0);
+    __syncthreads();
+    {
+        LAS float* qn = (LAS float*)L;
+        for (int i = tid; i < 2048; i += 512) qn[i] = bf2f(WSP(bf16, WS_QSN)[(size_t)s * 2048 + i]);
+        __syncthreads();
+        const int r = tid & 255, lh = tid >> 8; const bf16* WK = WSP(bf16, WS_WKV);
+        for (int h = 0; h < 8; ++h) { float a0 = 0.f, a1 = 0.f;
+#pragma unroll 8
+            for (int d = 0; d < 64; ++d) { const float w = bf2f(WK[(size_t)(h * 64 + d) * 256 + r]); a0 += w * qn[(2 * lh) * 512 + h * 64 + d]; a1 += w * qn[(2 * lh + 1) * 512 + h * 64 + d]; }
+            *(LAS bf16*)(L + MG_Q + ((2 * lh) * 8 + h) * AD_QRS + r * 2) = (bf16)f2bf(a0 * SCL2); *(LAS bf16*)(L + MG_Q + ((2 * lh + 1) * 8 + h) * AD_QRS + r * 2) = (bf16)f2bf(a1 * SCL2); }
+        for (int i = tid; i < 1024; i += 512) { const int row = i >> 5, j = i & 31; *(LAS bf16*)(L + MG_Q + row * AD_QRS + (256 + j) * 2) = WSP(bf16, WS_QSR)[((size_t)s * 32 + row) * 32 + j]; }
+        if (tid < 288) { const int key = tid / 72, c = tid % 72;
+            const v2u w = c < 64 ? *(const v2u*)(WSP(bf16, WS_CKV) + ((size_t)MP + s * 4 + key) * 256 + 4 * c) : *(const v2u*)(WSP(bf16, WS_KRS) + ((size_t)s * 4 + key) * 32 + 4 * (c - 64));
+            *(LAS v2u*)(L + MG_NEWK + key * 576 + 8 * c) = w; }
+        if (tid < 32) { ((LAS float*)(L + MG_MBUF))[tid] = -1e30f; ((LAS int*)(L + MG_PGS))[tid] = F.ptab()[s * 64 + split * 32 + tid]; }
+        __syncthreads();
+    }
+    DecRegs RA, RB;
+    const float* ck_ = F.cache_kv(); const float* cr_ = F.cache_kr();
+    if (MODE & 2) { dec_issue(L, ck_, cr_, 0, tid, RA); dec_issue(L, ck_, cr_, 1, tid, RB); } else { RA.r = (f32x4){0.f, 0.f, 0.f, 0.f}; for (int q = 0; q < 4; ++q) RA.k[q] = RA.r; RB = RA; }
+    float ld = 0.f; f32x16 od = {};
+    int g = 0;
+#pragma unroll 1
+    for (int uu = 0; uu < 2; ++uu) {
+        const int bh = v >> 4, qb = uu == 0 ? (v & 15) : 31 - (v & 15);
+        const int b = bh >> 3, h = bh & 7, q0 = qb * 256, NT = 4 * (qb + 1), qrel = wid * 32 + r32;
+        const bf16* Qw = WSP(bf16, WS_QP) + ((size_t)bh * SEQ + q0 + wid * 32 + r32) * 96 + hi * 8;
+        bf16x8 qr[6];
+#pragma unroll
+        for (int d0 = 0; d0 < 6; ++d0) qr[d0] = *(const bf16x8*)(Qw + d0 * 16);
+        asm volatile("" : "+v"(qr[0]), "+v"(qr[1]), "+v"(qr[2]), "+v"(qr[3]), "+v"(qr[4]), "+v"(qr[5]));
+        const v4u* Kg = (const v4u*)(WSP(bf16, WS_KP) + (size_t)bh * 128 * 6144);
+        const v4u* Vg = (const v4u*)(WSP(bf16, WS_VP) + (size_t)bh * 128 * 4096);
+        LAS float* wsf = (LAS float*)(L + MG_AWS) + wid * 64;
+#define ATT_DMA(tt, bb) do { glds16(Kg + (size_t)(tt) * 768 + wid * 64 + lane, (unsigned)__builtin_amdgcn_readfirstlane((int)(lbase_ + MG_AK + (bb) * 12288 + wid * 1024))); \
+        glds16(Kg + (size_t)(tt) * 768 + (8 + (wid & 3)) * 64 + lane, (unsigned)__builtin_amdgcn_readfirstlane((int)(lbase_ + MG_AK + (bb) * 12288 + (8 + (wid & 3)) * 1024)));     \
+        glds16(Vg + (size_t)(tt) * 512 + wid * 64 + lane, (unsigned)__builtin_amdgcn_readfirstlane((int)(lbase_ + MG_AV + (bb) * 8192 + wid * 1024))); } while (0)
+        const unsigned lbase_ = (unsigned)(size_t)L;
+        ATT_DMA(0, 0);
+        float m = -1e30f, l = 0.f; f32x16 o0 = {}, o1 = {};
+#pragma unroll 1
+#define MG_STEP(tt, RR) do { \
+            if ((MODE & 2) && (tt) >= 2 && g + 1 < 128) asm volatile("s_waitcnt vmcnt(8)" ::: "memory");     \
+            else asm volatile("s_waitcnt vmcnt(0)" ::: "memory"); \
+            asm volatile("" : "+v"(RR.k[0]), "+v"(RR.k[1]), "+v"(RR.k[2]), "+v"(RR.k[3]), "+v"(RR.r)); \
+            DEC_PRE(g, RR); \
+            if ((MODE & 2) && (tt) > 0 && g + 1 < 128) asm volatile("s_waitcnt vmcnt(5) lgkmcnt(0)\n\ts_barrier" ::: "memory"); \
+            else asm volatile("s_waitcnt vmcnt(0) lgkmcnt(0)\n\ts_barrier" ::: "memory"); \
+            if ((tt) + 1 < NT) ATT_DMA((tt) + 1, ((tt) + 1) & 1); \
+            asm volatile("" ::: "memory"); \
+            if ((MODE & 2) && g + 2 < 128) dec_issue(L, ck_, cr_, g + 2, tid, RR);     \
+            asm volatile("" ::: "memory"); \
+            if (MODE & 1) att_tile(L, (tt) & 1, (tt) - (NT - 4), lane, wid, qr, m, l, o0, o1); \
+            DEC_POST(g, RR); ++g; } while (0)
+        for (int t = 0; t < NT; t += 2) { MG_STEP(t, RA); MG_STEP(t + 1, RB); }
+#undef MG_STEP
+        l += __shfl_xor(l, 32);
+        if (hi == 0) wsf[32 + r32] = 1.f / l;
+        LDS_WAIT();
+        bf16* Ow = WSP(bf16, (MODE & 8) ? WS_U : WS_OATT) + ((size_t)b * SEQ + q0 + wid * 32) * 512 + h * 64 + r32;
+#pragma unroll
+        for (int r = 0; r < 16; ++r) { const int qrow = crow(r, hi); const float f = wsf[32 + qrow]; Ow[(size_t)qrow * 512] = (bf16)f2bf(o0[r] * f); Ow[(size_t)qrow * 512 + 32] = (bf16)f2bf(o1[r] * f); }
+        LDS_WAIT();
+#undef ATT_DMA
+    }
+#pragma unroll 1
+    for (; g <= 2 * NST; ) {
+        asm volatile("s_waitcnt vmcnt(0)" ::: "memory"); asm volatile("" : "+v"(RA.k[0]), "+v"(RA.k[1]), "+v"(RA.k[2]), "+v"(RA.k[3]), "+v"(RA.r));
+        DEC_PRE(g, RA); __syncthreads(); if ((MODE & 2) && g + 2 < 128) dec_issue(L, ck_, cr_, g + 2, tid, RA); DEC_POST(g, RA); ++g;
+        asm volatile("s_waitcnt vmcnt(0)" ::: "memory"); asm volatile("" : "+v"(RB.k[0]), "+v"(RB.k[1]), "+v"(RB.k[2]), "+v"(RB.k[3]), "+v"(RB.r));
+        DEC_PRE(g, RB); __syncthreads(); if ((MODE & 2) && g + 2 < 128) dec_issue(L, ck_, cr_, g + 2, tid, RB); DEC_POST(g, RB); ++g;
+    }
+    float* OP = WSP(float, (MODE & 8) ? WS_X2 : WS_OPART) + ((size_t)(s * 2 + split) * 32) * 256 + wid * 32 + r32;
+#pragma unroll
+    for (int r = 0; r < 16; ++r) OP[(size_t)crow(r, hi) * 256] = od[r];
+    if (wid == 0 && hi == 0) { float* ML = WSP(float, (MODE & 8) ? WS_X2 + 16 * MiB : WS_ML) + ((size_t)(s * 2 + split) * 32 + r32) * 2; ML[0] = ((const LAS float*)(L + MG_MBUF))[r32]; ML[1] = ld; }
+    __syncthreads();
+}
+
 
 #ifndef PROBE
 #define PROBE (-1)
 #endif
 #define GWDEF const int gw = F.vcu * NWAVES + F.wave, NGW = F.G * NWAVES
 __device__ __forceinline__ void ph0(Frame& F) { p0_prologue(F); }
-__device__ __forceinline__ void ph1(Frame& F) { GWDEF; const float* ADA = WSP(float, WS_ADA); const int lane = tid_fresh() & 63;
-    for (int m = gw; m < MT; m += NGW) { const float* a = ADA + (size_t)arow_of(m) * 6144; norm_mod_row<true>(xrow_of(F, m), F.g_mix(), a + 1024, a, WSP(bf16, WS_H1) + (size_t)m * 1024, lane); } }
+struct RowsP1 { const float* xp; const float* xs; const float* ada; bf16* H;
+    __device__ __forceinline__ const float* x(int m) const { return m < MP ? xp + (size_t)m * DM : xs + (size_t)(m - MP) * DM; }
+    __device__ __forceinline__ const float* sc(int m) const { return ada + (size_t)arow_of(m) * 6144 + 1024; }
+    __device__ __forceinline__ const float* sh(int m) const { return ada + (size_t)arow_of(m) * 6144; }
+    __device__ __forceinline__ void* o(int m) const { return H + (size_t)m * 1024; } };
+__device__ __forceinline__ void ph1(Frame& F) { GWDEF; const int lane = tid_fresh() & 63; const RowsP1 R{F.xp(), F.xs(), WSP(float, WS_ADA), WSP(bf16, WS_H1)}; const float* g = F.g_mix();
+    for (int m = gw; m < MT; m += 4 * NGW) { if (m + 3 * NGW < MT) norm_mod_rows4<true>(R, g, m, NGW, lane); else for (int mm = m; mm < MT; mm += NGW) norm_mod_row<true>(R.x(mm), g, R.sc(mm), R.sh(mm), R.o(mm), lane); } }
 __device__ __forceinline__ void ph2(Frame& F) { pg8::Gemm g{WSP(bf16, WS_H1), WSP(bf16, WS_WIN), MT, NPROJ, 1024}; pg8::StaticOrder S; S.init(MT, NPROJ, F.G, (int)blockIdx.x);
     pg8::EpiProj E{WSP(bf16, WS_PROJ), WSP(float, WS_DTRAW)};
     pg8::gemm_phase<pg8::EpiProj, pg8::StaticOrder, true, true>(F.lds, g, S, E); }
@@ -961,24 +1241,53 @@
 __device__ __forceinline__ void ph5_a(Frame& F) { ssd_scan(F); for (int u = F.vcu; u < 1024; u += F.G) ssd_sample_unit(F, u); __syncthreads(); }
 __device__ __forceinline__ void ph5_dec(Frame& F) { for (int u = F.vcu; u < 256; u += F.G) attn_decode_unit(F, u >> 1, u & 1); }
 __device__ __forceinline__ void ph5_att(Frame& F) { for (int v = F.vcu; v < 256; v += F.G) { attn_prompt_unit(F, v >> 4, v & 15); attn_prompt_unit(F, v >> 4, 31 - (v & 15)); } }
-__device__ __forceinline__ void ph5(Frame& F) { ph5_a(F); if (PROBE == 20) ph5_a(F); ph5_dec(F); if (PROBE == 21) ph5_dec(F); ph5_att(F); if (PROBE == 22) ph5_att(F); }
+__device__ __forceinline__ void ph5_m(Frame& F) { for (int v = F.vcu; v < 256; v += F.G) p5_merged_round<7>(F, v); }
+#if PROBE >= 100
+__device__ __forceinline__ void ph5_var(Frame& F) { for (int v = F.vcu; v < 256; v += F.G) p5_merged_round<(PROBE - 100) | 8>(F, v); }
+#else
+__device__ __forceinline__ void ph5_var(Frame& F) {}
+#endif
+#ifndef MERGED
+#define MERGED 1
+#endif
+__device__ __forceinline__ void ph5(Frame& F) { ph5_a(F); if (PROBE == 20) ph5_a(F);
+    if (MERGED) { ph5_m(F); if (PROBE == 23) ph5_m(F); if (PROBE >= 100) ph5_var(F); }
+    else { ph5_dec(F); if (PROBE == 21) ph5_dec(F); ph5_att(F); if (PROBE == 22) ph5_att(F); } }
 __device__ __forceinline__ void ph6(Frame& F) { { GWDEF; const int lane = tid_fresh() & 63; for (int t = gw; t < 256; t += NGW) sample_ov_tile(F, t, lane); }
     for (int u = F.vcu; u < 256; u += F.G) ssd_off_unit(F, u); }
 __device__ __forceinline__ void ph7(Frame& F) { GWDEF; const int lane = tid_fresh() & 63; for (int m = gw; m < MT; m += NGW) p6_row(F, m, lane); }
-__device__ __forceinline__ void ph8(Frame& F) { pg8::Gemm g{WSP(bf16, WS_AMIX), WSP(bf16, WS_WOUT), MT, 1024, 1024}; pg8::StaticOrder S; S.init(MT, 1024, F.G, (int)blockIdx.x);
+__device__ __forceinline__ void ph8(Frame& F) { pg8::Gemm g{WSP(bf16, WS_AMIX), WSP(bf16, WS_WOUT), MP, 1024, 1024}; pg8::StaticOrder S; S.init(MP, 1024, F.G, (int)blockIdx.x);
     pg8::EpiRes E{F.xp(), F.xs(), WSP(float, WS_X1), WSP(float, WS_ADA), 2048};
-    pg8::gemm_phase<pg8::EpiRes, pg8::StaticOrder, true, true>(F.lds, g, S, E); }
-__device__ __forceinline__ void ph9(Frame& F) { GWDEF; const float* ADA = WSP(float, WS_ADA); const int lane = tid_fresh() & 63;
-    for (int m = gw; m < MT; m += NGW) { const float* a = ADA + (size_t)arow_of(m) * 6144; norm_mod_row<true>(WSP(float, WS_X1) + (size_t)m * 1024, F.g_mlp(), a + 4096, a + 3072, WSP(bf16, WS_H1) + (size_t)m * 1024, lane); } }
-__device__ __forceinline__ void ph10(Frame& F) { pg8::Gemm g{WSP(bf16, WS_H1), WSP(bf16, WS_WUP), MT, DFF, 1024}; pg8::StaticOrder S; S.init(MT, DFF, F.G, (int)blockIdx.x);
+    pg8::gemm_phase<pg8::EpiRes, pg8::StaticOrder, true, true>(F.lds, g, S, E);
+    __syncthreads();
+    SEpiRes SE{F.xs(), WSP(float, WS_X1), WSP(float, WS_ADA), 2048};
+    sgemm_sample<4, SEpiRes>(F, WSP(bf16, WS_AMIX) + (size_t)MP * 1024, WSP(bf16, WS_WOUT), 1024, 1024, SE); }
+struct RowsP9 { const float* X1; const float* ada; bf16* H;
+    __device__ __forceinline__ const float* x(int m) const { return X1 + (size_t)m * 1024; }
+    __device__ __forceinline__ const float* sc(int m) const { return ada + (size_t)arow_of(m) * 6144 + 4096; }
+    __device__ __forceinline__ const float* sh(int m) const { return ada + (size_t)arow_of(m) * 6144 + 3072; }
+    __device__ __forceinline__ void* o(int m) const { return H + (size_t)m * 1024; } };
+__device__ __forceinline__ void ph9(Frame& F) { GWDEF; const int lane = tid_fresh() & 63; const RowsP9 R{WSP(float, WS_X1), WSP(float, WS_ADA), WSP(bf16, WS_H1)}; const float* g = F.g_mlp();
+    for (int m = gw; m < MT; m += 4 * NGW) { if (m + 3 * NGW < MT) norm_mod_rows4<true>(R, g, m, NGW, lane); else for (int mm = m; mm < MT; mm += NGW) norm_mod_row<true>(R.x(mm), g, R.sc(mm), R.sh(mm), R.o(mm), lane); } }
+__device__ __forceinline__ void ph10(Frame& F) { pg8::Gemm g{WSP(bf16, WS_H1), WSP(bf16, WS_WUP), MP, DFF, 1024}; pg8::StaticOrder S; S.init(MP, DFF, F.G, (int)blockIdx.x);
     pg8::EpiUp E{WSP(bf16, WS_U)};
-    pg8::gemm_phase<pg8::EpiUp, pg8::StaticOrder, true, true>(F.lds, g, S, E); }
-__device__ __forceinline__ void ph11(Frame& F) { pg8::Gemm g{WSP(bf16, WS_U), WSP(bf16, WS_WDOWN), MT, 1024, DFF}; pg8::StaticOrder S; S.init(MT, 1024, F.G, (int)blockIdx.x);
+    pg8::gemm_phase<pg8::EpiUp, pg8::StaticOrder, true, true>(F.lds, g, S, E);
+    __syncthreads();
+    SEpiUp SE{WSP(bf16, WS_U)};
+    sgemm_sample<1, SEpiUp>(F, WSP(bf16, WS_H1) + (size_t)MP * 1024, WSP(bf16, WS_WUP), DFF, 1024, SE); }
+__device__ __forceinline__ void ph11(Frame& F) { pg8::Gemm g{WSP(bf16, WS_U), WSP(bf16, WS_WDOWN), MP, 1024, DFF}; pg8::StaticOrder S; S.init(MP, 1024, F.G, (int)blockIdx.x);
     pg8::EpiRes E{WSP(float, WS_X1), WSP(float, WS_X1) + (size_t)MP * 1024, WSP(float, WS_X2), WSP(float, WS_ADA), 5120};
-    pg8::gemm_phase<pg8::EpiRes, pg8::StaticOrder, true, true>(F.lds, g, S, E); }
-__device__ __forceinline__ void ph12(Frame& F) { GWDEF; const int lane = tid_fresh() & 63; const float* AF = WSP(float, WS_ADAF);
-    for (int m = gw; m < MT; m += NGW) { const float* a = AF + (size_t)arow_of(m) * 2048; float* o = m < MP ? F.out + O_YP + (size_t)m * 1024 : F.out + O_YS + (size_t)(m - MP) * 1024;
-        norm_mod_row<false>(WSP(float, WS_X2) + (size_t)m * 1024, F.g_fin(), a + 1024, a, o, lane); } }
+    pg8::gemm_phase<pg8::EpiRes, pg8::StaticOrder, true, true>(F.lds, g, S, E);
+    __syncthreads();
+    SEpiRes SE{WSP(float, WS_X1) + (size_t)MP * 1024, WSP(float, WS_X2), WSP(float, WS_ADA), 5120};
+    sgemm_sample<4, SEpiRes>(F, WSP(bf16, WS_U) + (size_t)MP * 4096, WSP(bf16, WS_WDOWN), 1024, DFF, SE); }
+struct RowsP12 { const float* X2; const float* adaf; float* out;
+    __device__ __forceinline__ const float* x(int m) const { return X2 + (size_t)m * 1024; }
+    __device__ __forceinline__ const float* sc(int m) const { return adaf + (size_t)arow_of(m) * 2048 + 1024; }
+    __device__ __forceinline__ const float* sh(int m) const { return adaf + (size_t)arow_of(m) * 2048; }
+    __device__ __forceinline__ void* o(int m) const { return m < MP ? out + O_YP + (size_t)m * 1024 : out + O_YS + (size_t)(m - MP) * 1024; } };
+__device__ __forceinline__ void ph12(Frame& F) { GWDEF; const int lane = tid_fresh() & 63; const RowsP12 R{WSP(float, WS_X2), WSP(float, WS_ADAF), F.out}; const float* g = F.g_fin();
+    for (int m = gw; m < MT; m += 4 * NGW) { if (m + 3 * NGW < MT) norm_mod_rows4<false>(R, g, m, NGW, lane); else for (int mm = m; mm < MT; mm += NGW) norm_mod_row<false>(R.x(mm), g, R.sc(mm), R.sh(mm), R.o(mm), lane); } }
 
 __global__ void __launch_bounds__(NWAVES * 64, 2) hymba_fwd(Args args) {
     extern __shared__ __attribute__((aligned(16))) unsigned char lds[];
```

Result: faster. 1.398 ms (-8.7%).
